# Kernel optimization log

Measured on AMD Instinct MI355X. Metric: run time of the kernel, lower is better.

## Reference

```python
"""One inference step (prompt group + sample group, shared weights) of a hybrid causal decoder layer.

Layer (pre-RMSNorm, plain residuals):
  x += 0.5 * SwiGLU_1(rms(x))                       (macaron half-step FFN)
  h  = rms(x); u = h @ w_in                           (single combined input projection)
  A: dilated sliding-window softmax attention, 3 head groups (window, dilation) =
     (128,1),(512,4),(2048,16), 4 heads x 128 each, ALiBi, keys gathered by stride,
     groups merged slot-wise by their softmax denominators -> (.., 4*128)
  B: gated DeltaNet, 8 heads, dk=dv=128, causal depthwise conv (width 4) on q/k/v,
     per-head decay, chunked exact form, gated head RMSNorm -> (.., 1024)
  x += (sig(gA) * (oA @ w_proj_a) + sig(gB) * (oB @ w_proj_b)) @ w_out
  x += 0.5 * SwiGLU_2(rms(x))
then a final RMSNorm.

Inputs: x_prompt (BATCH, SEQ, D_MODEL); x_sample (DEC_BATCH, DEC_SEQ, D_MODEL) at positions
PAST_LEN..PAST_LEN+DEC_SEQ-1; cache_kv_w128/w512/w2048 (DEPTH, DEC_BATCH, min(W, PAST_LEN), 2, 4, 128)
holding k/v of the last min(W, PAST_LEN) past positions per window group; state_conv
(DEPTH, DEC_BATCH, 3, 3072) pre-conv q/k/v rows; state_ssm (DEPTH, DEC_BATCH, 8, 128, 128).

Returns (y_prompt, y_sample,
  kv_w128_prompt (DEPTH, BATCH, min(128,SEQ), 2, 4, 128), kv_w512_prompt (.., min(512,SEQ), ..),
  kv_w2048_prompt (.., min(2048,SEQ), ..), conv_prompt (DEPTH, BATCH, 3, 3072),
  ssm_prompt (DEPTH, BATCH, 8, 128, 128),
  kv_w128_sample (DEPTH, DEC_BATCH, DEC_SEQ, 2, 4, 128), kv_w512_sample (same), kv_w2048_sample (same),
  conv_sample (DEPTH, DEC_BATCH, 3, 3072), ssm_sample (DEPTH, DEC_BATCH, 8, 128, 128)).
Window-buffer outputs hold the rows written this step (prompt: its last min(W,SEQ) rows;
sample: its DEC_SEQ new rows); conv/ssm outputs are the updated states.
"""
import math, functools
import jax, jax.numpy as jnp
from jax import lax

D_MODEL = 1024
BATCH = 4
SEQ = 4096
DEPTH = 1
DEC_BATCH = 128
DEC_SEQ = 4
PAST_LEN = 2048

A_GROUPS = ((128, 1), (512, 4), (2048, 16))
A_HEADS_PER_GROUP = 4
A_HEADS = 12
A_HEAD_DIM = 128
A_WIDTH = A_HEADS * A_HEAD_DIM
A_OUT = A_HEADS_PER_GROUP * A_HEAD_DIM
A_BLOCK = 128
G_HEADS = 8
G_DK = 128
G_DV = 128
G_QK = G_HEADS * G_DK
G_V = G_HEADS * G_DV
G_CONV_CH = 2 * G_QK + G_V
G_CONV = 4
G_CHUNK = 64
N_BRANCH = 2
D_FF = 2816
NORM_EPS = 1e-6
IN_SIZES = (A_WIDTH, A_WIDTH, A_WIDTH, G_CONV_CH, G_V, G_HEADS, G_HEADS, N_BRANCH * D_MODEL)
IN_WIDTH = 3 * A_WIDTH + G_CONV_CH + G_V + 2 * G_HEADS + N_BRANCH * D_MODEL


def _rms(x, w):
    xf = x.astype(jnp.float32)
    y = xf * lax.rsqrt(jnp.mean(xf * xf, axis=-1, keepdims=True) + NORM_EPS)
    return (y * w.astype(jnp.float32)).astype(x.dtype)


def _swiglu(x, w_gu, w_down):
    gate, up = jnp.split(x @ w_gu, 2, axis=-1)
    return (jax.nn.silu(gate) * up) @ w_down


def _split_cols(u, sizes):
    idx, acc = [], 0
    for s in sizes[:-1]:
        acc += s
        idx.append(acc)
    return jnp.split(u, idx, axis=-1)


def _alibi_slopes():
    return jnp.exp2(-8.0 * jnp.arange(1, A_HEADS + 1, dtype=jnp.float32) / A_HEADS)


def _dilated_prompt(q, k, v, window, dil, slopes):
    B, T, H, E = q.shape
    n = T // dil
    nb = -(-n // A_BLOCK)
    npad = nb * A_BLOCK
    wsub = window // dil

    def to_sub(a):
        a = a.reshape(B, n, dil, H, E).transpose(0, 2, 1, 3, 4)
        return jnp.pad(a, ((0, 0), (0, 0), (A_BLOCK, npad - n), (0, 0), (0, 0)))

    def band(a):
        a = to_sub(a)
        prev = a[:, :, :npad].reshape(B, dil, nb, A_BLOCK, H, E)
        cur = a[:, :, A_BLOCK:].reshape(B, dil, nb, A_BLOCK, H, E)
        return jnp.concatenate([prev, cur], axis=3)

    qs = to_sub(q)[:, :, A_BLOCK:].reshape(B, dil, nb, A_BLOCK, H, E)
    kb, vb = band(k), band(v)
    s = jnp.einsum('brnqhe,brnkhe->brnhqk', qs, kb, preferred_element_type=jnp.float32) * (E ** -0.5)
    qi = jnp.arange(A_BLOCK)[:, None]
    kj = jnp.arange(2 * A_BLOCK)[None, :]
    delta = A_BLOCK + qi - kj
    kpos = jnp.arange(nb)[:, None, None] * A_BLOCK + kj[None] - A_BLOCK
    valid = (delta >= 0) & (delta <= wsub) & (kpos >= 0)
    bias = -slopes.astype(jnp.float32)[:, None, None] * (dil * delta).astype(jnp.float32)
    s = jnp.where(valid[:, None], s + bias, -jnp.inf)
    m = jnp.max(s, axis=-1, keepdims=True)
    p = jnp.exp(s - m)
    den = jnp.sum(p, axis=-1)
    o = jnp.einsum('brnhqk,brnkhe->brnqhe', p, vb.astype(jnp.float32)) / jnp.swapaxes(den, -1, -2)[..., None]
    lse = jnp.swapaxes(m[..., 0] + jnp.log(den), -1, -2)
    o = o.reshape(B, dil, npad, H, E)[:, :, :n].transpose(0, 2, 1, 3, 4).reshape(B, T, H, E)
    lse = lse.reshape(B, dil, npad, H)[:, :, :n].transpose(0, 2, 1, 3).reshape(B, T, H)
    return o, lse


def _dilated_sample(q, k, v, kv_buf, window, dil, slopes):
    Bd, S, H, E = q.shape
    wb = kv_buf.shape[1]
    kc = jnp.concatenate([kv_buf[:, :, 0].astype(k.dtype), k], axis=1)
    vc = jnp.concatenate([kv_buf[:, :, 1].astype(v.dtype), v], axis=1)
    j = jnp.arange(window // dil + 1)
    idx = wb + jnp.arange(S)[:, None] - dil * j[None, :]
    valid = idx >= 0
    idx = jnp.maximum(idx, 0)
    kg = kc[:, idx]
    vg = vc[:, idx]
    s = jnp.einsum('bshe,bsjhe->bhsj', q, kg, preferred_element_type=jnp.float32) * (E ** -0.5)
    s = jnp.where(valid, s - slopes.astype(jnp.float32)[:, None, None] * (dil * j).astype(jnp.float32), -jnp.inf)
    m = jnp.max(s, axis=-1, keepdims=True)
    p = jnp.exp(s - m)
    den = jnp.sum(p, axis=-1)
    o = jnp.einsum('bhsj,bsjhe->bshe', p, vg.astype(jnp.float32)) / jnp.swapaxes(den, 1, 2)[..., None]
    lse = jnp.swapaxes(m[..., 0] + jnp.log(den), 1, 2)
    return o, lse


def _merge_groups(outs, lses, dtype):
    o = jnp.stack(outs, axis=0)
    w = jax.nn.softmax(jnp.stack(lses, axis=0), axis=0)
    o = jnp.sum(w[..., None] * o, axis=0)
    B, T = o.shape[:2]
    return o.reshape(B, T, A_OUT).astype(dtype)


def _group_heads(gi):
    return slice(gi * A_HEADS_PER_GROUP, (gi + 1) * A_HEADS_PER_GROUP)


def _attn_prompt(q, k, v, slopes):
    T = q.shape[1]
    outs, lses, rows = [], [], []
    for gi, (win, dil) in enumerate(A_GROUPS):
        hs = _group_heads(gi)
        kg, vg = k[:, :, hs], v[:, :, hs]
        o, l = _dilated_prompt(q[:, :, hs], kg, vg, win, dil, slopes[hs])
        keep = min(win, T)
        rows.append(jnp.stack([kg[:, T - keep:], vg[:, T - keep:]], axis=2))
        outs.append(o)
        lses.append(l)
    return _merge_groups(outs, lses, q.dtype), rows


def _attn_sample(q, k, v, bufs, slopes):
    outs, lses, rows = [], [], []
    for gi, (win, dil) in enumerate(A_GROUPS):
        hs = _group_heads(gi)
        kg, vg = k[:, :, hs], v[:, :, hs]
        o, l = _dilated_sample(q[:, :, hs], kg, vg, bufs[gi], win, dil, slopes[hs])
        rows.append(jnp.stack([kg, vg], axis=2))
        outs.append(o)
        lses.append(l)
    return _merge_groups(outs, lses, q.dtype), rows


def _short_conv(u, buf, w):
    T = u.shape[1]
    full = jnp.concatenate([buf, u], axis=1)
    y = full[:, :T] * w[0]
    for j in range(1, G_CONV):
        y = y + full[:, j:j + T] * w[j]
    return y, full[:, T:]


def _l2norm(x):
    return x * lax.rsqrt(jnp.sum(x * x, axis=-1, keepdims=True) + NORM_EPS)


def _gated_delta_chunked(q, k, v, g, beta, s0):
    B, T, H, _ = q.shape
    C = min(G_CHUNK, T)
    nc = -(-T // C)
    pad = nc * C - T

    def chunks(a):
        a = jnp.pad(a, ((0, 0), (0, pad)) + ((0, 0),) * (a.ndim - 2))
        a = a.reshape((B, nc, C) + a.shape[2:])
        return jnp.moveaxis(a, (1, 3), (0, 2))

    qc, kc, vc, gc, bc = (chunks(a) for a in (q, k, v, g, beta))
    gc = jnp.cumsum(gc, axis=-1)
    incl = jnp.tril(jnp.ones((C, C), bool))
    strict = jnp.tril(jnp.ones((C, C), bool), -1)
    decay = jnp.exp(jnp.where(incl, gc[..., :, None] - gc[..., None, :], -jnp.inf))
    kb = kc * bc[..., None]
    a_low = jnp.where(strict, jnp.einsum('nbhik,nbhjk->nbhij', kb, kc) * decay, 0.0)
    t_mat = a_low + jnp.eye(C, dtype=a_low.dtype)
    solve = functools.partial(lax.linalg.triangular_solve, left_side=True, lower=True, unit_diagonal=True)
    u = solve(t_mat, vc * bc[..., None])
    w = solve(t_mat, kb * jnp.exp(gc)[..., None])
    qk = jnp.einsum('nbhik,nbhjk->nbhij', qc, kc) * decay
    qg = qc * jnp.exp(gc)[..., None]
    kd = kc * jnp.exp(gc[..., -1:] - gc)[..., None]
    g_end = jnp.exp(gc[..., -1])

    def step(s, xs):
        u_i, w_i, qk_i, qg_i, kd_i, ge_i = xs
        v_new = u_i - jnp.einsum('bhck,bhkv->bhcv', w_i, s)
        o_i = jnp.einsum('bhck,bhkv->bhcv', qg_i, s) + jnp.einsum('bhcj,bhjv->bhcv', qk_i, v_new)
        s = s * ge_i[..., None, None] + jnp.einsum('bhck,bhcv->bhkv', kd_i, v_new)
        return s, o_i

    s_end, o = lax.scan(step, s0, (u, w, qk, qg, kd, g_end))
    o = jnp.transpose(o, (1, 0, 3, 2, 4)).reshape(B, nc * C, H, -1)[:, :T]
    return o, s_end


def _gated_deltanet(qkv, z, b_logit, a_logit, conv_buf, s0, conv_w, a_log, dt_bias, norm_w):
    B, T, _ = qkv.shape
    y, conv_new = _short_conv(qkv, conv_buf.astype(qkv.dtype), conv_w)
    y = jax.nn.silu(y.astype(jnp.float32))
    q, k, v = jnp.split(y, [G_QK, 2 * G_QK], axis=-1)
    q = _l2norm(q.reshape(B, T, G_HEADS, G_DK)) * (G_DK ** -0.5)
    k = _l2norm(k.reshape(B, T, G_HEADS, G_DK))
    v = v.reshape(B, T, G_HEADS, G_DV)
    beta = jax.nn.sigmoid(b_logit.astype(jnp.float32))
    g = -jnp.exp(a_log.astype(jnp.float32)) * jax.nn.softplus(a_logit.astype(jnp.float32) + dt_bias.astype(jnp.float32))
    o, s_new = _gated_delta_chunked(q, k, v, g, beta, s0.astype(jnp.float32))
    o = o * lax.rsqrt(jnp.mean(o * o, axis=-1, keepdims=True) + NORM_EPS) * norm_w.astype(jnp.float32)
    o = o * jax.nn.silu(z.astype(jnp.float32).reshape(B, T, G_HEADS, G_DV))
    return o.reshape(B, T, G_V).astype(qkv.dtype), conv_new, s_new


def _layer(x, attn_a, conv_buf, s0, norm_ffn1, w_ffn1_gu, w_ffn1_down, norm_mix, w_in, conv_w,
           gdn_a_log, gdn_dt_bias, gdn_norm, w_proj_a, w_proj_b, w_out, norm_ffn2, w_ffn2_gu, w_ffn2_down):
    B, T, _ = x.shape
    x = x + 0.5 * _swiglu(_rms(x, norm_ffn1), w_ffn1_gu, w_ffn1_down)
    h = _rms(x, norm_mix)
    qa, ka, va, qkv_b, z_b, b_b, a_b, gate = _split_cols(h @ w_in, IN_SIZES)
    heads = lambda t: t.reshape(B, T, A_HEADS, A_HEAD_DIM)
    o_a, kv_rows = attn_a(heads(qa), heads(ka), heads(va))
    o_b, conv_new, s_new = _gated_deltanet(qkv_b, z_b, b_b, a_b, conv_buf, s0, conv_w,
                                           gdn_a_log, gdn_dt_bias, gdn_norm)
    gt = jax.nn.sigmoid(gate.astype(jnp.float32))
    merged = (gt[..., :D_MODEL] * (o_a @ w_proj_a).astype(jnp.float32)
              + gt[..., D_MODEL:] * (o_b @ w_proj_b).astype(jnp.float32))
    x = x + merged.astype(x.dtype) @ w_out
    x = x + 0.5 * _swiglu(_rms(x, norm_ffn2), w_ffn2_gu, w_ffn2_down)
    return x, kv_rows, conv_new, s_new


def setup_inputs(seed: int = 0) -> dict:
    key = jax.random.key(seed)
    ks = jax.random.split(key, 24)
    f32 = jnp.float32
    nrm = lambda k, shape, scale: jax.random.normal(k, shape, f32) * scale
    gain = lambda k, shape: 1.0 + 0.02 * jax.random.normal(k, shape, f32)
    wins = [min(w, PAST_LEN) for (w, _) in A_GROUPS]
    kv_shape = lambda wb: (DEPTH, DEC_BATCH, wb, 2, A_HEADS_PER_GROUP, A_HEAD_DIM)
    dt = jnp.exp(jax.random.uniform(ks[14], (DEPTH, G_HEADS), f32, math.log(1e-3), math.log(0.1)))
    return {
        'x_prompt': nrm(ks[0], (BATCH, SEQ, D_MODEL), 1.0),
        'x_sample': nrm(ks[1], (DEC_BATCH, DEC_SEQ, D_MODEL), 1.0),
        'cache_kv_w128': nrm(ks[2], kv_shape(wins[0]), 1.0),
        'cache_kv_w512': nrm(ks[3], kv_shape(wins[1]), 1.0),
        'cache_kv_w2048': nrm(ks[4], kv_shape(wins[2]), 1.0),
        'state_conv': nrm(ks[5], (DEPTH, DEC_BATCH, G_CONV - 1, G_CONV_CH), 1.0),
        'state_ssm': nrm(ks[6], (DEPTH, DEC_BATCH, G_HEADS, G_DK, G_DV), 0.1),
        'norm_ffn1': gain(ks[7], (DEPTH, D_MODEL)),
        'w_ffn1_gu': nrm(ks[8], (DEPTH, D_MODEL, 2 * D_FF), D_MODEL ** -0.5),
        'w_ffn1_down': nrm(ks[9], (DEPTH, D_FF, D_MODEL), D_FF ** -0.5),
        'norm_mix': gain(ks[10], (DEPTH, D_MODEL)),
        'w_in': nrm(ks[11], (DEPTH, D_MODEL, IN_WIDTH), D_MODEL ** -0.5),
        'conv_w': nrm(ks[12], (DEPTH, G_CONV, G_CONV_CH), G_CONV ** -0.5),
        'gdn_a_log': jnp.log(jax.random.uniform(ks[13], (DEPTH, G_HEADS), f32, 1.0, 16.0)),
        'gdn_dt_bias': dt + jnp.log(-jnp.expm1(-dt)),
        'gdn_norm': gain(ks[15], (DEPTH, G_DV)),
        'w_proj_a': nrm(ks[16], (DEPTH, A_OUT, D_MODEL), A_OUT ** -0.5),
        'w_proj_b': nrm(ks[17], (DEPTH, G_V, D_MODEL), G_V ** -0.5),
        'w_out': nrm(ks[18], (DEPTH, D_MODEL, D_MODEL), D_MODEL ** -0.5),
        'norm_ffn2': gain(ks[19], (DEPTH, D_MODEL)),
        'w_ffn2_gu': nrm(ks[20], (DEPTH, D_MODEL, 2 * D_FF), D_MODEL ** -0.5),
        'w_ffn2_down': nrm(ks[21], (DEPTH, D_FF, D_MODEL), D_FF ** -0.5),
        'norm_out': gain(ks[22], (D_MODEL,)),
    }


def reference(x_prompt, x_sample, cache_kv_w128, cache_kv_w512, cache_kv_w2048, state_conv, state_ssm,
              norm_ffn1, w_ffn1_gu, w_ffn1_down, norm_mix, w_in, conv_w, gdn_a_log, gdn_dt_bias, gdn_norm,
              w_proj_a, w_proj_b, w_out, norm_ffn2, w_ffn2_gu, w_ffn2_down, norm_out):
    slopes = _alibi_slopes()
    xp, xs = x_prompt, x_sample
    bp = xp.shape[0]
    p_rows = [[], [], []]
    s_rows = [[], [], []]
    p_conv, p_ssm, s_conv, s_ssm = [], [], [], []
    for l in range(DEPTH):
        lw = (norm_ffn1[l], w_ffn1_gu[l], w_ffn1_down[l], norm_mix[l], w_in[l], conv_w[l],
              gdn_a_log[l], gdn_dt_bias[l], gdn_norm[l], w_proj_a[l], w_proj_b[l], w_out[l],
              norm_ffn2[l], w_ffn2_gu[l], w_ffn2_down[l])
        conv0 = jnp.zeros((bp, G_CONV - 1, G_CONV_CH), xp.dtype)
        ssm0 = jnp.zeros((bp, G_HEADS, G_DK, G_DV), jnp.float32)
        attn_p = functools.partial(_attn_prompt, slopes=slopes)
        xp, rows, cb, sb = _layer(xp, attn_p, conv0, ssm0, *lw)
        for gi in range(len(A_GROUPS)):
            p_rows[gi].append(rows[gi])
        p_conv.append(cb)
        p_ssm.append(sb)
        bufs = (cache_kv_w128[l], cache_kv_w512[l], cache_kv_w2048[l])
        attn_s = functools.partial(_attn_sample, bufs=bufs, slopes=slopes)
        xs, rows, cb, sb = _layer(xs, attn_s, state_conv[l], state_ssm[l], *lw)
        for gi in range(len(A_GROUPS)):
            s_rows[gi].append(rows[gi])
        s_conv.append(cb)
        s_ssm.append(sb)
    y_prompt = _rms(xp, norm_out)
    y_sample = _rms(xs, norm_out)
    return (y_prompt, y_sample,
            jnp.stack(p_rows[0]), jnp.stack(p_rows[1]), jnp.stack(p_rows[2]), jnp.stack(p_conv), jnp.stack(p_ssm),
            jnp.stack(s_rows[0]), jnp.stack(s_rows[1]), jnp.stack(s_rows[2]), jnp.stack(s_conv), jnp.stack(s_ssm))
```

## Files before the change

### kernel.hip

```cpp
#include <hip/hip_runtime.h>
#include <cstdio>
#include <cstdint>
#define MK_N_LAUNCHES 1
namespace pg8 {
#define PG8_LAS __attribute__((address_space(3)))
typedef unsigned short bf16_t;
typedef short bf16x8 __attribute__((ext_vector_type(8)));
typedef float f32x4 __attribute__((ext_vector_type(4)));
typedef unsigned u32x4 __attribute__((ext_vector_type(4)));
constexpr int BM = 256, BK = 64, HALF = 128, HTB = HALF * BK * 2  , STAGE_BYTES = 8 * HTB, NXCD = 8, WGM = 8;

__host__ __device__ __forceinline__ int lds_byte(int r, int c) { const int st = (r >> 4) * 2 + (c >> 5), rr = r & 15, cc = c & 31, ob = rr * 64 + cc * 2; return st * 1024 + (ob ^ (((ob >> 9) & 1) << 5)); }
__host__ __device__ __forceinline__ void stage_rc(int b, int& R, int& C) { const int st = b / 1024, sb = b % 1024, swz = sb ^ (((sb >> 9) & 1) << 5); R = (st >> 1) * 16 + swz / 64; C = (st & 1) * 32 + (swz % 64) / 2; }
__host__ __device__ __forceinline__ int perm32(int rho) { const int n = rho >> 4, i = rho & 15; return 8 * (i >> 2) + 4 * n + (i & 3); }

struct Unit { int pm, pn; };
struct Gemm { const bf16_t* A; const bf16_t* Bt; int M, N, K; };
struct StaticOrder {
    int nM, nN, nwg, G, c;
    __host__ __device__ void init(int M, int N, int G_, int c_) { nM = M / BM; nN = N / BM; nwg = nM * nN; G = G_; c = c_; }
    __host__ __device__ bool next(int i, Unit& u) const {
        const long L = (long)i * G + c; if (L >= nwg) return false;
        int wgid = (int)L; { const int q = nwg / NXCD, r = nwg % NXCD, xcd = wgid % NXCD, off = wgid / NXCD; wgid = (xcd < r ? xcd * (q + 1) : r * (q + 1) + (xcd - r) * q) + off; }
        const int nig = WGM * nN, gid = wgid / nig, fm = gid * WGM, gsz = (nM - fm) < WGM ? (nM - fm) : WGM;
        u.pm = fm + ((wgid % nig) % gsz); u.pn = (wgid % nig) / gsz; return true;
    }
    __device__ __forceinline__ void a_ready(const Unit&) const {}
    __device__ __forceinline__ void done(const Unit&) const {}
};
__device__ __forceinline__ unsigned cvt_pk_bf16(float lo, float hi) { unsigned r; asm volatile("v_cvt_pk_bf16_f32 %0, %1, %2" : "=v"(r) : "v"(lo), "v"(hi)); return r; }
typedef float f32x2 __attribute__((ext_vector_type(2)));
template <class Epi, class Sched, bool ALIGN_EPI = false, bool SP2 = false>
__device__ __forceinline__ void gemm_phase(PG8_LAS unsigned char* lds, const Gemm g, const Sched& S, const Epi& E) {
    const int tid = threadIdx.x, wid = __builtin_amdgcn_readfirstlane(tid >> 6), lane = tid & 63, wr = wid >> 2, wc = wid & 3, fr = lane & 15, fq = lane >> 4;
    const int K = g.K, nt = K / BK;
    unsigned voffA[2], voffB[2];
#pragma unroll
    for (int i = 0; i < 2; ++i) { int R, C; stage_rc(tid * 16 + i * 8192, R, C); const int Rb = Epi::PERM ? ((R & ~31) + perm32(R & 31)) : R;
        voffA[i] = (unsigned)(R * K + C) * 2u; voffB[i] = (unsigned)(Rb * K + C) * 2u; }
    const size_t kstep = (size_t)(BK * 2);
    const size_t hstep = (size_t)HALF * K * 2;
    const size_t tstep = 2 * hstep;
    const unsigned ldsw = (unsigned)wid * 1024u;
    const int aoff = lds_byte(wr * 64 + fr, fq * 8), boff = lds_byte(wc * 32 + fr, fq * 8);
#define PG8_SA(b, h) (((b) * 2 + (h)) * HTB)
#define PG8_SB(b, h) ((4 + (b) * 2 + (h)) * HTB)
#define PG8_STAGE(bufoff, gbase, voff) do { _Pragma("unroll") for (int _i = 0; _i < 2; ++_i) \
        __builtin_amdgcn_global_load_lds((const unsigned*)((const char*)(gbase) + (voff)[_i]), (PG8_LAS unsigned*)(lds + (bufoff) + ldsw + _i * 8192), 16, 0, 0); } while (0)
#define PG8_LDA(dst, b, h) do { _Pragma("unroll") for (int m = 0; m < 4; ++m) _Pragma("unroll") for (int k = 0; k < 2; ++k) dst[m][k] = *(const PG8_LAS bf16x8*)(lds + PG8_SA(b, h) + aoff + m * 2048 + k * 1024); } while (0)
#define PG8_LDB(dst, b, h) do { _Pragma("unroll") for (int n = 0; n < 2; ++n) _Pragma("unroll") for (int k = 0; k < 2; ++k) dst[n][k] = *(const PG8_LAS bf16x8*)(lds + PG8_SB(b, h) + boff + n * 2048 + k * 1024); } while (0)
#define PG8_MMA(ai, bj, At, Bt) do { __builtin_amdgcn_s_setprio(1); _Pragma("unroll") for (int m = 0; m < 4; ++m) _Pragma("unroll") for (int n = 0; n < 2; ++n) _Pragma("unroll") for (int k = 0; k < 2; ++k) \
        acc[ai][bj][m][n] = __builtin_amdgcn_mfma_f32_16x16x32_bf16(Bt[n][k], At[m][k], acc[ai][bj][m][n], 0, 0, 0); __builtin_amdgcn_s_setprio(0); } while (0)
#define PG8_WAIT_V(n) asm volatile("s_waitcnt vmcnt(" #n ")" ::: "memory")
#define PG8_WAIT_L(n) asm volatile("s_waitcnt lgkmcnt(" #n ")" ::: "memory")
#define PG8_BAR __builtin_amdgcn_s_barrier()
#define PG8_SCHED __builtin_amdgcn_sched_barrier(0)
    Unit cur, nxt; int ui = 0;
    if (!S.next(0, cur)) return;
    f32x4 acc[2][2][4][2];
#pragma unroll
    for (int a = 0; a < 2; ++a)
#pragma unroll
        for (int b = 0; b < 2; ++b)
#pragma unroll
            for (int m = 0; m < 4; ++m)
#pragma unroll
                for (int n = 0; n < 2; ++n) acc[a][b][m][n] = (f32x4){0.f, 0.f, 0.f, 0.f};
    bf16x8 At[4][2], B0[2][2], B1[2][2];
    const char* cA = (const char*)g.A + (size_t)cur.pm * tstep; const char* cB = (const char*)g.Bt + (size_t)cur.pn * tstep;
    S.a_ready(cur);
    if constexpr (SP2) {
        PG8_STAGE(PG8_SB(0, 0), cB, voffB); PG8_STAGE(PG8_SB(0, 1), cB + hstep, voffB); PG8_STAGE(PG8_SA(0, 0), cA, voffA); PG8_STAGE(PG8_SA(0, 1), cA + hstep, voffA);
        if (wr == 1) PG8_BAR;
        PG8_WAIT_V(2); PG8_BAR;
        PG8_STAGE(PG8_SB(1, 0), cB + kstep, voffB); PG8_STAGE(PG8_SA(1, 0), cA + kstep, voffA); PG8_STAGE(PG8_SB(1, 1), cB + hstep + kstep, voffB);
        PG8_WAIT_V(6); PG8_BAR;
    } else {
        PG8_STAGE(PG8_SB(0, 0), cB, voffB); PG8_STAGE(PG8_SA(0, 0), cA, voffA); PG8_STAGE(PG8_SB(0, 1), cB + hstep, voffB); PG8_STAGE(PG8_SA(0, 1), cA + hstep, voffA);
        if (wr == 1) PG8_BAR;
        PG8_WAIT_V(4); PG8_BAR;
        PG8_STAGE(PG8_SB(1, 0), cB + kstep, voffB); PG8_STAGE(PG8_SA(1, 0), cA + kstep, voffA); PG8_STAGE(PG8_SB(1, 1), cB + hstep + kstep, voffB);
        PG8_WAIT_V(6); PG8_BAR;
    }
    for (;;) {
        const bool has_next = S.next(ui + 1, nxt);
        const char* nA = has_next ? (const char*)g.A + (size_t)nxt.pm * tstep : cA; const char* nB = has_next ? (const char*)g.Bt + (size_t)nxt.pn * tstep : cB;
        for (int t = 0; t < nt; t += 2) {
            const bool last = (t == nt - 2);
            const char* a1 = cA + (size_t)(t + 1) * kstep;
            const char* a2 = last ? nA : cA + (size_t)(t + 2) * kstep; const char* b2 = last ? nB : cB + (size_t)(t + 2) * kstep;
            const char* a3 = a2 + kstep; const char* b3 = b2 + kstep;
            if (last && has_next) S.a_ready(nxt);
            if constexpr (SP2) {
            PG8_LDB(B0, 0, 0); PG8_LDB(B1, 0, 1); PG8_SCHED; PG8_LDA(At, 0, 0); PG8_STAGE(PG8_SA(1, 1), a1 + hstep, voffA);
            PG8_WAIT_V(8); PG8_WAIT_L(0); PG8_BAR; PG8_MMA(0, 0, At, B0); PG8_MMA(0, 1, At, B1); PG8_BAR; PG8_SCHED;
            PG8_LDA(At, 0, 1); PG8_STAGE(PG8_SB(0, 0), b2, voffB); PG8_STAGE(PG8_SB(0, 1), b2 + hstep, voffB); PG8_STAGE(PG8_SA(0, 0), a2, voffA);
            PG8_WAIT_V(8); PG8_WAIT_L(0); PG8_BAR; PG8_MMA(1, 0, At, B0); PG8_MMA(1, 1, At, B1); PG8_BAR; PG8_SCHED;
            PG8_LDB(B0, 1, 0); PG8_LDB(B1, 1, 1); PG8_SCHED; PG8_LDA(At, 1, 0); PG8_STAGE(PG8_SA(0, 1), a2 + hstep, voffA);
            PG8_WAIT_V(8); PG8_WAIT_L(0); PG8_BAR; PG8_MMA(0, 0, At, B0); PG8_MMA(0, 1, At, B1); PG8_BAR; PG8_SCHED;
            PG8_LDA(At, 1, 1); PG8_STAGE(PG8_SB(1, 0), b3, voffB); PG8_STAGE(PG8_SB(1, 1), b3 + hstep, voffB); PG8_STAGE(PG8_SA(1, 0), a3, voffA);
            PG8_WAIT_V(8); PG8_WAIT_L(0); PG8_BAR; PG8_MMA(1, 0, At, B0); PG8_MMA(1, 1, At, B1); PG8_BAR; PG8_SCHED;
            } else {
            PG8_LDB(B0, 0, 0); PG8_SCHED; PG8_LDA(At, 0, 0); PG8_STAGE(PG8_SA(1, 1), a1 + hstep, voffA);
            PG8_WAIT_L(8); PG8_BAR; PG8_WAIT_L(0); PG8_MMA(0, 0, At, B0); PG8_BAR; PG8_SCHED;
            PG8_LDB(B1, 0, 1); PG8_STAGE(PG8_SB(0, 0), b2, voffB);
            PG8_BAR; PG8_WAIT_L(0); PG8_MMA(0, 1, At, B1); PG8_BAR;
            PG8_LDA(At, 0, 1); PG8_STAGE(PG8_SA(0, 0), a2, voffA);
            PG8_BAR; PG8_WAIT_L(0); PG8_MMA(1, 0, At, B0); PG8_BAR; PG8_SCHED;
            PG8_STAGE(PG8_SB(0, 1), b2 + hstep, voffB);
            PG8_WAIT_V(6); PG8_BAR; PG8_MMA(1, 1, At, B1); PG8_BAR;
            PG8_LDB(B0, 1, 0); PG8_SCHED; PG8_LDA(At, 1, 0); PG8_STAGE(PG8_SA(0, 1), a2 + hstep, voffA);
            PG8_WAIT_L(8); PG8_BAR; PG8_WAIT_L(0); PG8_MMA(0, 0, At, B0); PG8_BAR; PG8_SCHED;
            PG8_LDB(B1, 1, 1); PG8_STAGE(PG8_SB(1, 0), b3, voffB);
            PG8_BAR; PG8_WAIT_L(0); PG8_MMA(0, 1, At, B1); PG8_BAR;
            PG8_LDA(At, 1, 1); PG8_STAGE(PG8_SA(1, 0), a3, voffA);
            PG8_BAR; PG8_WAIT_L(0); PG8_MMA(1, 0, At, B0); PG8_BAR; PG8_SCHED;
            PG8_STAGE(PG8_SB(1, 1), b3 + hstep, voffB);
            PG8_WAIT_V(6); PG8_BAR; PG8_MMA(1, 1, At, B1); PG8_BAR;
            }
        }
        if constexpr (ALIGN_EPI) { if (wr == 0) PG8_BAR; }
        if constexpr (!Epi::AFTER_DRAIN) { E(acc, cur, wr, wc, fr, fq); S.done(cur); }
        if (!has_next) break;
#pragma unroll
        for (int a = 0; a < 2; ++a)
#pragma unroll
            for (int b = 0; b < 2; ++b)
#pragma unroll
                for (int m = 0; m < 4; ++m)
#pragma unroll
                    for (int n = 0; n < 2; ++n) acc[a][b][m][n] = (f32x4){0.f, 0.f, 0.f, 0.f};
        cur = nxt; cA = nA; cB = nB; ++ui;
        if constexpr (ALIGN_EPI) { if (wr == 1) PG8_BAR; }
    }
    PG8_WAIT_V(0);
    if constexpr (!ALIGN_EPI) { if (wr == 0) PG8_BAR; }
    PG8_BAR;
    if constexpr (Epi::AFTER_DRAIN) { E.fused(acc, cur, wr, wc, fr, fq, lds, wid, lane); S.done(cur); }
#undef PG8_SA
#undef PG8_SB
#undef PG8_STAGE
#undef PG8_LDA
#undef PG8_LDB
#undef PG8_MMA
#undef PG8_WAIT_V
#undef PG8_WAIT_L
#undef PG8_BAR
#undef PG8_SCHED
}
}

constexpr int D = 1024, MP = 16384, MS = 512, MT = MP + MS, FF = 2816, NGU = 2 * FF;
constexpr int SEQ = 4096, NB = 4, DB = 128, DS = 4;
constexpr int NIN = 10768, NINP = 11008;
constexpr int U_QA = 0, U_KA = 1536, U_VA = 3072, U_QKVB = 4608, U_Z = 7680, U_GATE = 8704, U_BA = 10752;
constexpr float EPS = 1e-6f;

namespace pg8 {
typedef unsigned u32x2 __attribute__((ext_vector_type(2)));
__device__ __forceinline__ float sigm(float x) { return __builtin_amdgcn_rcpf(1.f + __expf(-x)); }
__device__ __forceinline__ float bf2f(unsigned short b) { return __uint_as_float(((unsigned)b) << 16); }
__device__ __forceinline__ float bflo(unsigned w) { return __uint_as_float(w << 16); }
__device__ __forceinline__ float bfhi(unsigned w) { return __uint_as_float(w & 0xffff0000u); }

struct EpiSwiglu {
    static constexpr bool PERM = true, AFTER_DRAIN = false;
    bf16_t* O; const float* rs; int mode;
    __device__ __forceinline__ void operator()(const f32x4 (&acc)[2][2][4][2], const Unit& u, int wr, int wc, int fr, int fq) const {
        const int row0 = u.pm * BM + wr * 64 + fr, col0 = u.pn * 128 + wc * 32 + 8 * fq;
#pragma unroll
        for (int ai = 0; ai < 2; ++ai)
#pragma unroll
            for (int m = 0; m < 4; ++m) {
                const int row = row0 + ai * HALF + m * 16;
                float r = rs[row]; if (mode) r = rsqrtf(r * (1.0f / D) + EPS);
                float o[8];
#pragma unroll
                for (int n = 0; n < 2; ++n)
#pragma unroll
                    for (int j = 0; j < 4; ++j) { const float g = acc[ai][0][m][n][j] * r, up = acc[ai][1][m][n][j] * r; o[4 * n + j] = g * sigm(g) * up; }
                u32x4 w; w.x = cvt_pk_bf16(o[0], o[1]); w.y = cvt_pk_bf16(o[2], o[3]); w.z = cvt_pk_bf16(o[4], o[5]); w.w = cvt_pk_bf16(o[6], o[7]);
                *(u32x4*)(O + (size_t)row * FF + col0) = w;
            }
    }
};
struct EpiResid {
    static constexpr bool PERM = false, AFTER_DRAIN = false;
    const float* base; const float* base2; float* out; bf16_t* xb; float* ssq; float scale;
    __device__ __forceinline__ void operator()(const f32x4 (&acc)[2][2][4][2], const Unit& u, int wr, int wc, int fr, int fq) const {
        const int row0 = u.pm * BM + wr * 64 + fr, col0 = u.pn * BM + wc * 32 + 4 * fq;
        const float* base = (u.pm * BM < MP) ? this->base : base2;
#pragma unroll
        for (int ai = 0; ai < 2; ++ai)
#pragma unroll
            for (int m = 0; m < 4; ++m) {
                const int row = row0 + ai * HALF + m * 16; const size_t off = (size_t)row * D + col0; float s = 0.f;
#pragma unroll
                for (int bj = 0; bj < 2; ++bj)
#pragma unroll
                    for (int n = 0; n < 2; ++n) {
                        const f32x4 b = *(const f32x4*)(base + off + bj * HALF + n * 16); const f32x4 v = b + acc[ai][bj][m][n] * scale;
                        *(f32x4*)(out + off + bj * HALF + n * 16) = v;
                        if (xb) { u32x2 w; w.x = cvt_pk_bf16(v[0], v[1]); w.y = cvt_pk_bf16(v[2], v[3]); *(u32x2*)(xb + off + bj * HALF + n * 16) = w; }
                        s += (v[0] * v[0] + v[1] * v[1]) + (v[2] * v[2] + v[3] * v[3]);
                    }
                s += __shfl_xor(s, 16); s += __shfl_xor(s, 32);
                if (fq == 0) atomicAdd(ssq + row, s);
            }
    }
};
template <int MODE> struct EpiResidB {
    static constexpr bool PERM = true, AFTER_DRAIN = false;
    const float* basef; const float* basef2; const bf16_t* baseb; bf16_t* outb; float* outf; float* ssq; float scale;
    __device__ __forceinline__ void operator()(const f32x4 (&acc)[2][2][4][2], const Unit& u, int wr, int wc, int fr, int fq) const {
        const int row0 = u.pm * BM + wr * 64 + fr, col0 = u.pn * BM + wc * 32 + 8 * fq;
        const float* bf = (u.pm * BM < MP) ? basef : basef2;
#pragma unroll
        for (int ai = 0; ai < 2; ++ai)
#pragma unroll
            for (int m = 0; m < 4; ++m) {
                const int row = row0 + ai * HALF + m * 16; float s = 0.f;
#pragma unroll
                for (int bj = 0; bj < 2; ++bj) {
                    const size_t off = (size_t)row * D + col0 + bj * HALF; f32x4 b0, b1;
                    if (MODE == 0) { b0 = *(const f32x4*)(bf + off); b1 = *(const f32x4*)(bf + off + 4); }
                    else { const u32x4 p = *(const u32x4*)(baseb + off); b0 = (f32x4){bflo(p.x), bfhi(p.x), bflo(p.y), bfhi(p.y)}; b1 = (f32x4){bflo(p.z), bfhi(p.z), bflo(p.w), bfhi(p.w)}; }
                    const f32x4 v0 = b0 + acc[ai][bj][m][0] * scale, v1 = b1 + acc[ai][bj][m][1] * scale;
                    if (MODE == 2) { *(f32x4*)(outf + off) = v0; *(f32x4*)(outf + off + 4) = v1; }
                    else { u32x4 w; w.x = cvt_pk_bf16(v0[0], v0[1]); w.y = cvt_pk_bf16(v0[2], v0[3]); w.z = cvt_pk_bf16(v1[0], v1[1]); w.w = cvt_pk_bf16(v1[2], v1[3]); *(u32x4*)(outb + off) = w; }
                    s += ((v0[0] * v0[0] + v0[1] * v0[1]) + (v0[2] * v0[2] + v0[3] * v0[3])) + ((v1[0] * v1[0] + v1[1] * v1[1]) + (v1[2] * v1[2] + v1[3] * v1[3]));
                }
                s += __shfl_xor(s, 16); s += __shfl_xor(s, 32);
                if (fq == 0) atomicAdd(ssq + row, s);
            }
    }
};
struct EpiU {
    static constexpr bool PERM = true, AFTER_DRAIN = false;
    bf16_t* U; float* BA; const float* ssq;
    __device__ __forceinline__ void operator()(const f32x4 (&acc)[2][2][4][2], const Unit& u, int wr, int wc, int fr, int fq) const {
        const int row0 = u.pm * BM + wr * 64 + fr, col0 = u.pn * BM + wc * 32 + 8 * fq;
        const bool ba = (u.pn * BM == U_BA);
#pragma unroll
        for (int ai = 0; ai < 2; ++ai)
#pragma unroll
            for (int m = 0; m < 4; ++m) {
                const int row = row0 + ai * HALF + m * 16; const float r = rsqrtf(ssq[row] * (1.0f / D) + EPS);
                if (!ba) {
#pragma unroll
                    for (int bj = 0; bj < 2; ++bj) { const f32x4 v0 = acc[ai][bj][m][0] * r, v1 = acc[ai][bj][m][1] * r;
                        u32x4 w; w.x = cvt_pk_bf16(v0[0], v0[1]); w.y = cvt_pk_bf16(v0[2], v0[3]); w.z = cvt_pk_bf16(v1[0], v1[1]); w.w = cvt_pk_bf16(v1[2], v1[3]);
                        *(u32x4*)(U + (size_t)row * NINP + col0 + bj * HALF) = w; }
                } else if (wc == 0 && fq < 2) {
                    *(f32x4*)(BA + (size_t)row * 16 + 8 * fq) = acc[ai][0][m][0] * r; *(f32x4*)(BA + (size_t)row * 16 + 8 * fq + 4) = acc[ai][0][m][1] * r;
                }
            }
    }
};
template <int SECOND> struct EpiGate {
    static constexpr bool PERM = true, AFTER_DRAIN = false;
    const bf16_t* U; const bf16_t* M1; bf16_t* O;
    __device__ __forceinline__ void operator()(const f32x4 (&acc)[2][2][4][2], const Unit& u, int wr, int wc, int fr, int fq) const {
        const int row0 = u.pm * BM + wr * 64 + fr, col0 = u.pn * BM + wc * 32 + 8 * fq;
#pragma unroll
        for (int ai = 0; ai < 2; ++ai)
#pragma unroll
            for (int m = 0; m < 4; ++m) {
                const int row = row0 + ai * HALF + m * 16;
#pragma unroll
                for (int bj = 0; bj < 2; ++bj) {
                    const int col = col0 + bj * HALF;
                    const u32x4 g = *(const u32x4*)(U + (size_t)row * NINP + U_GATE + SECOND * D + col);
                    float o[8]; const f32x4 a0 = acc[ai][bj][m][0], a1 = acc[ai][bj][m][1];
                    o[0] = sigm(bflo(g.x)) * a0[0]; o[1] = sigm(bfhi(g.x)) * a0[1]; o[2] = sigm(bflo(g.y)) * a0[2]; o[3] = sigm(bfhi(g.y)) * a0[3];
                    o[4] = sigm(bflo(g.z)) * a1[0]; o[5] = sigm(bfhi(g.z)) * a1[1]; o[6] = sigm(bflo(g.w)) * a1[2]; o[7] = sigm(bfhi(g.w)) * a1[3];
                    if (SECOND) { const u32x4 p = *(const u32x4*)(M1 + (size_t)row * D + col);
                        o[0] += bflo(p.x); o[1] += bfhi(p.x); o[2] += bflo(p.y); o[3] += bfhi(p.y); o[4] += bflo(p.z); o[5] += bfhi(p.z); o[6] += bflo(p.w); o[7] += bfhi(p.w); }
                    u32x4 w; w.x = cvt_pk_bf16(o[0], o[1]); w.y = cvt_pk_bf16(o[2], o[3]); w.z = cvt_pk_bf16(o[4], o[5]); w.w = cvt_pk_bf16(o[6], o[7]);
                    *(u32x4*)(O + (size_t)row * D + col) = w;
                }
            }
    }
};
}

#define GAS __attribute__((address_space(1)))
#define LAS __attribute__((address_space(3)))
typedef unsigned short bf16;
typedef unsigned v4u __attribute__((ext_vector_type(4)));
typedef unsigned v2u __attribute__((ext_vector_type(2)));
typedef float f32x4 __attribute__((ext_vector_type(4)));
typedef float f32x2 __attribute__((ext_vector_type(2)));
typedef short bf16x8 __attribute__((ext_vector_type(8)));
typedef short bf16x4 __attribute__((ext_vector_type(4)));
typedef GAS unsigned gu32;
#define RLX_AGENT __ATOMIC_RELAXED, __HIP_MEMORY_SCOPE_AGENT
#define LDS_WAIT() asm volatile("s_waitcnt lgkmcnt(0)" ::: "memory")
#define VM_WAIT() asm volatile("s_waitcnt vmcnt(0)" ::: "memory")
__device__ __forceinline__ unsigned f2bf(float f) { unsigned u = __builtin_bit_cast(unsigned, f); return (u + 0x7fffu + ((u >> 16) & 1u)) >> 16; }
typedef __bf16 bf16x2_t __attribute__((ext_vector_type(2)));
__device__ __forceinline__ unsigned pk2(float lo, float hi) { const bf16x2_t v = __builtin_convertvector((f32x2){lo, hi}, bf16x2_t); return __builtin_bit_cast(unsigned, v); }
__device__ __forceinline__ float bf2f(unsigned short b) { return __uint_as_float(((unsigned)b) << 16); }
__device__ __forceinline__ float bflo(unsigned w) { return __uint_as_float(w << 16); }
__device__ __forceinline__ float bfhi(unsigned w) { return __uint_as_float(w & 0xffff0000u); }
__device__ __forceinline__ float sigm(float x) { return __builtin_amdgcn_rcpf(1.f + __expf(-x)); }
__device__ __forceinline__ float siluf(float x) { return x * __builtin_amdgcn_rcpf(1.f + __expf(-x)); }
__device__ __forceinline__ float wave_sum(float v) {
#pragma unroll
    for (int o = 1; o < 64; o <<= 1) v += __shfl_xor(v, o);
    return v;
}
__device__ __forceinline__ float wave_max(float v) {
#pragma unroll
    for (int o = 1; o < 64; o <<= 1) v = fmaxf(v, __shfl_xor(v, o));
    return v;
}
template <int CTRL> __device__ __forceinline__ float dpp_f(float v) { return __builtin_bit_cast(float, __builtin_amdgcn_update_dpp(0, __builtin_bit_cast(int, v), CTRL, 0xf, 0xf, true)); }
__device__ __forceinline__ float row_sum16(float v) { v += dpp_f<0xB1>(v); v += dpp_f<0x4E>(v); v += dpp_f<0x141>(v); v += dpp_f<0x140>(v); return v; }
__device__ __forceinline__ f32x4 mfma16(bf16x8 a, bf16x8 b, f32x4 c) { return __builtin_amdgcn_mfma_f32_16x16x32_bf16(a, b, c, 0, 0, 0); }
__device__ __forceinline__ bf16x8 pack8(f32x4 a, f32x4 b) {
    v4u w; w.x = pk2(a[0], a[1]); w.y = pk2(a[2], a[3]); w.z = pk2(b[0], b[1]); w.w = pk2(b[2], b[3]); return __builtin_bit_cast(bf16x8, w);
}
#define WG_BARRIER() do { asm volatile("s_waitcnt lgkmcnt(0)" ::: "memory"); __builtin_amdgcn_s_barrier(); asm volatile("" ::: "memory"); } while (0)
#define XB_TMO      128
#define XB_XCNT(j)  (256  + 64 * (j))
#define XB_XSUB(j)  (1280 + 64 * (j))
#define XB_XGEN(j)  (2304 + 64 * (j))
#define XB_TOP      3328
#define XB_TOPGEN   3392
#define XCD_BAR_WORDS 3456
#define XB_SPIN_CAP (1u << 18)

__device__ __forceinline__ unsigned xb_ld(unsigned* p)              { return __hip_atomic_load(p, __ATOMIC_RELAXED, __HIP_MEMORY_SCOPE_AGENT); }
__device__ __forceinline__ unsigned xb_add(unsigned* p, unsigned v) { return __hip_atomic_fetch_add(p, v, __ATOMIC_RELAXED, __HIP_MEMORY_SCOPE_AGENT); }
__device__ __forceinline__ unsigned xb_xcc_id() { return (unsigned)__builtin_amdgcn_s_getreg((3 << 11) | 20) & 0xFu; }
#define XB_SPIN(cond, bar) do { unsigned _sp = 0; while (cond) { __builtin_amdgcn_s_sleep(1); \
    if ((++_sp & 255u) == 0u) { if (xb_ld(&(bar)[XB_TMO])) break; if (_sp > XB_SPIN_CAP) { atomicAdd(&(bar)[XB_TMO], 1u); break; } } } } while (0)

struct XcdBarrier {
    unsigned* bar; unsigned x;
    volatile LAS unsigned* st;
};

__device__ __forceinline__ XcdBarrier xcd_barrier_post(unsigned* bar, volatile LAS unsigned* st) {
    XcdBarrier b; b.bar = bar; b.x = xb_xcc_id(); b.st = st;
    if (threadIdx.x == 0) (void)xb_add(&bar[XB_XCNT(b.x)], 1u);
    return b;
}
__device__ __forceinline__ void xcd_barrier_complete(unsigned* bar, unsigned x, unsigned& nloc, unsigned& nx) {
    const unsigned G = gridDim.x * gridDim.y * gridDim.z;
    unsigned sum, cnt, mine, sp = 0u;
    for (;;) {
        sum = 0u; cnt = 0u; mine = 0u;
#pragma unroll
        for (unsigned j = 0; j < 16; ++j) { const unsigned c = xb_ld(&bar[XB_XCNT(j)]); sum += c; cnt += (c > 0u) ? 1u : 0u; mine = (j == x) ? c : mine; }
        if (sum == G) break;
        __builtin_amdgcn_s_sleep(1);
        if ((++sp & 255u) == 0u) { if (xb_ld(&bar[XB_TMO])) break; if (sp > XB_SPIN_CAP) { atomicAdd(&bar[XB_TMO], 1u); break; } }
    }
    nloc = mine > 0u ? mine : 1u; nx = cnt > 0u ? cnt : 1u;
}

__device__ __forceinline__ void xcd_barrier(const XcdBarrier& b) {
    asm volatile("s_waitcnt vmcnt(0)" ::: "memory");
    __syncthreads();
    if (threadIdx.x == 0) {
        unsigned* bar = b.bar;
        __builtin_amdgcn_s_waitcnt(0);
        unsigned nloc = b.st[0], nx = b.st[1];
        if (nloc == 0u) { xcd_barrier_complete(bar, b.x, nloc, nx); b.st[0] = nloc; b.st[1] = nx; }
        const unsigned old = xb_add(&bar[XB_XSUB(b.x)], 1u);
        const unsigned gen = old / nloc;
        if (old + 1u == (gen + 1u) * nloc) {
            __builtin_amdgcn_fence(__ATOMIC_RELEASE, "agent");
            asm volatile("s_waitcnt vmcnt(0)" ::: "memory");
            const unsigned og = xb_add(&bar[XB_TOP], 1u);
            const unsigned tg = og / nx;
            if (og + 1u == (tg + 1u) * nx) xb_add(&bar[XB_TOPGEN], 1u);
            else XB_SPIN(xb_ld(&bar[XB_TOPGEN]) == tg, bar);
            __builtin_amdgcn_fence(__ATOMIC_ACQUIRE, "agent");
            xb_add(&bar[XB_XGEN(b.x)], 1u);
            asm volatile("s_waitcnt vmcnt(0)" ::: "memory");
        } else {
            XB_SPIN(xb_ld(&bar[XB_XGEN(b.x)]) == gen, bar);
            __builtin_amdgcn_fence(__ATOMIC_ACQUIRE, "agent");
            asm volatile("s_waitcnt vmcnt(0)" ::: "memory");
        }
    }
    __syncthreads();
}


constexpr size_t MiB = 1u << 20;
constexpr size_t al256(size_t x) { return (x + 255) & ~(size_t)255; }
constexpr size_t WS_CTL = 0, CTL_ZERO_BYTES = 1 * MiB;
constexpr size_t WS_W1A = 1 * MiB;
constexpr size_t WS_W1B = WS_W1A + (size_t)NGU * D * 2;
constexpr size_t WS_WIN = WS_W1B + (size_t)D * FF * 2;
constexpr size_t WS_WPA = WS_WIN + (size_t)NINP * D * 2;
constexpr size_t WS_WPB = WS_WPA + (size_t)D * 512 * 2;
constexpr size_t WS_WOUT = WS_WPB + (size_t)D * D * 2;
constexpr size_t WS_W2A = WS_WOUT + (size_t)D * D * 2;
constexpr size_t WS_W2B = WS_W2A + (size_t)NGU * D * 2;
constexpr size_t WS_XB = al256(WS_W2B + (size_t)D * FF * 2);
constexpr size_t WS_RSTD1 = WS_XB + (size_t)MT * D * 2;
constexpr size_t WS_ACT = al256(WS_RSTD1 + (size_t)MT * 4);
constexpr size_t WS_X1 = WS_ACT + (size_t)MT * FF * 2;
constexpr size_t WS_X1B = WS_X1 + (size_t)MT * D * 4;
constexpr size_t WS_U = WS_X1B + (size_t)MT * D * 2;
constexpr size_t WS_BA = WS_U + (size_t)MT * NINP * 2;
constexpr size_t REC_BYTES = 90112;
constexpr int NREC = NB * 8 * 64;
constexpr size_t WS_REC = WS_BA + (size_t)MT * 16 * 4;
constexpr size_t WS_GE = WS_REC + (size_t)NREC * REC_BYTES;
constexpr size_t WS_OB = al256(WS_GE + (size_t)NREC * 4);
constexpr size_t WS_OG = WS_OB + (size_t)MT * D * 2;
constexpr size_t WS_LSE = WS_OG + (size_t)MT * 1536 * 2;
constexpr size_t WS_OA = al256(WS_LSE + (size_t)MT * 12 * 4);
constexpr size_t WS_M1 = WS_OA + (size_t)MT * 512 * 2;
constexpr size_t WS_MG = WS_M1 + (size_t)MT * D * 2;
constexpr size_t WS_X2 = WS_MG + (size_t)MT * D * 2;
constexpr size_t WS_X2B = WS_X2 + (size_t)MT * D * 4;
constexpr size_t WS_END = WS_X2B + (size_t)MT * D * 2;
constexpr int CW_TMO = 0;
constexpr int CW_BAR = 4096;
constexpr int CW_Q = 8192;
constexpr int CW_SSQ2 = 16384, CW_SSQ3 = CW_SSQ2 + 17408, CW_SSQ4 = CW_SSQ3 + 17408;
static_assert((CW_SSQ4 + 17408) * 4 <= (int)CTL_ZERO_BYTES, "CTL words inside the memset region");

constexpr size_t O_Y = 0;
constexpr size_t O_KVP0 = (size_t)MT * D;
constexpr size_t O_KVP1 = O_KVP0 + 524288;
constexpr size_t O_KVP2 = O_KVP1 + 2097152;
constexpr size_t O_CONVP = O_KVP2 + 8388608;
constexpr size_t O_SSMP = O_CONVP + 36864;
constexpr size_t O_KVS0 = O_SSMP + 524288;
constexpr size_t O_KVS1 = O_KVS0 + 524288;
constexpr size_t O_KVS2 = O_KVS1 + 524288;
constexpr size_t O_CONVS = O_KVS2 + 524288;
constexpr size_t O_SSMS = O_CONVS + 1179648;
constexpr size_t O_END = O_SSMS + 16777216;

constexpr int NWAVES = 8;
constexpr int RING_OFF = 0;
constexpr int LDSCTL_OFF = 151552, MISC_OFF = LDSCTL_OFF + 320;
constexpr int LDS_BYTES = 155648;

struct Frame {
    LAS unsigned char* lds;
    LAS unsigned char* ldv;
    volatile LAS unsigned* MISC;
    gu32* ctl;
    int tid, lane, wave, G, bx;
    const float* const* in; float* out; unsigned char* ws;
};
#define IN_XP 0
#define IN_XS 1
#define IN_C128 2
#define IN_C512 3
#define IN_C2048 4
#define IN_SCONV 5
#define IN_SSSM 6
#define IN_NF1 7
#define IN_W1GU 8
#define IN_W1D 9
#define IN_NMIX 10
#define IN_WIN 11
#define IN_CONVW 12
#define IN_ALOG 13
#define IN_DTB 14
#define IN_GNORM 15
#define IN_WPA 16
#define IN_WPB 17
#define IN_WOUT 18
#define IN_NF2 19
#define IN_W2GU 20
#define IN_W2D 21
#define IN_NOUT 22

template <class Map>
__device__ __forceinline__ void p0_transpose_item(const float* W, int K, int N, bf16* WT, const float* gain, LAS float* scr, int item, int lane, Map map) {
    const int nblk = (N + 31) / 32, kb = item / nblk, nb = item % nblk, k0 = 64 * kb, n0 = 32 * nb;
    const int nc = n0 + (lane & 31); const bool okc = nc < N;
    float wv[32];
#pragma unroll
    for (int i = 0; i < 32; ++i) { const int kk = 2 * i + (lane >> 5); wv[i] = okc ? W[(size_t)(k0 + kk) * N + nc] : 0.f; }
    if (gain) {
#pragma unroll
        for (int i = 0; i < 32; ++i) wv[i] *= gain[k0 + 2 * i + (lane >> 5)]; }
#pragma unroll
    for (int i = 0; i < 32; ++i) scr[(2 * i + (lane >> 5)) * 33 + (lane & 31)] = wv[i];
    LDS_WAIT(); asm volatile("" ::: "memory");
    const int c = lane & 7;
#pragma unroll
    for (int j = 0; j < 4; ++j) { const int n = (lane >> 3) + 8 * j; const LAS float* s = scr + (8 * c) * 33 + n;
        v4u o; o.x = pk2(s[0 * 33], s[1 * 33]); o.y = pk2(s[2 * 33], s[3 * 33]); o.z = pk2(s[4 * 33], s[5 * 33]); o.w = pk2(s[6 * 33], s[7 * 33]);
        if (n0 + n < N) *(GAS v4u*)(WT + (size_t)map(n0 + n) * K + k0 + 8 * c) = o; }
    LDS_WAIT(); asm volatile("" ::: "memory");
}
struct MapId { __device__ __forceinline__ int operator()(int c) const { return c; } };
struct MapGU { __device__ __forceinline__ int operator()(int c) const { return c < FF ? 256 * (c >> 7) + (c & 127) : 256 * ((c - FF) >> 7) + 128 + ((c - FF) & 127); } };
struct MapIn { __device__ __forceinline__ int operator()(int c) const { return c < 8704 ? c : (c < 8720 ? U_BA + (c - 8704) : c - 16); } };

__device__ __forceinline__ void p0_prologue(Frame& F) {
    LAS float* scr = (LAS float*)(F.ldv + RING_OFF + F.wave * 16384);
    const int gw = F.bx * NWAVES + F.wave, NGW = F.G * NWAVES;
    bf16* W1A = (bf16*)(F.ws + WS_W1A); bf16* W1B = (bf16*)(F.ws + WS_W1B); bf16* WIN = (bf16*)(F.ws + WS_WIN); bf16* WPA = (bf16*)(F.ws + WS_WPA);
    bf16* WPB = (bf16*)(F.ws + WS_WPB); bf16* WOUT = (bf16*)(F.ws + WS_WOUT); bf16* W2A = (bf16*)(F.ws + WS_W2A); bf16* W2B = (bf16*)(F.ws + WS_W2B);
    constexpr int I_GU = (D / 64) * (NGU / 32), I_DN = (FF / 64) * (D / 32), I_IN = (D / 64) * ((NIN + 31) / 32), I_PA = (512 / 64) * (D / 32), I_DD = (D / 64) * (D / 32);
    constexpr int NITEMS = 2 * I_GU + 2 * I_DN + I_IN + I_PA + 2 * I_DD;
    for (int it = gw; it < NITEMS; it += NGW) {
        int r = it;
        if (r < I_GU) { p0_transpose_item(F.in[IN_W1GU], D, NGU, W1A, F.in[IN_NF1], scr, r, F.lane, MapGU()); continue; } r -= I_GU;
        if (r < I_GU) { p0_transpose_item(F.in[IN_W2GU], D, NGU, W2A, F.in[IN_NF2], scr, r, F.lane, MapGU()); continue; } r -= I_GU;
        if (r < I_DN) { p0_transpose_item(F.in[IN_W1D], FF, D, W1B, nullptr, scr, r, F.lane, MapId()); continue; } r -= I_DN;
        if (r < I_DN) { p0_transpose_item(F.in[IN_W2D], FF, D, W2B, nullptr, scr, r, F.lane, MapId()); continue; } r -= I_DN;
        if (r < I_IN) { p0_transpose_item(F.in[IN_WIN], D, NIN, WIN, F.in[IN_NMIX], scr, r, F.lane, MapIn()); continue; } r -= I_IN;
        if (r < I_PA) { p0_transpose_item(F.in[IN_WPA], 512, D, WPA, nullptr, scr, r, F.lane, MapId()); continue; } r -= I_PA;
        if (r < I_DD) { p0_transpose_item(F.in[IN_WPB], D, D, WPB, nullptr, scr, r, F.lane, MapId()); continue; } r -= I_DD;
        p0_transpose_item(F.in[IN_WOUT], D, D, WOUT, nullptr, scr, r, F.lane, MapId());
    }
    { const int gt = F.bx * 512 + F.tid, NT = F.G * 512; GAS v4u* z = (GAS v4u*)(WIN + (size_t)NIN * D);
      for (int i = gt; i < (NINP - NIN) * D / 8; i += NT) z[i] = (v4u){0u, 0u, 0u, 0u}; }
    bf16* XB = (bf16*)(F.ws + WS_XB); float* RSTD1 = (float*)(F.ws + WS_RSTD1);
    for (int m0 = gw; m0 < MT; m0 += 2 * NGW) {
        f32x4 v[2][4]; float s[2];
#pragma unroll
        for (int r = 0; r < 2; ++r) { const int m = m0 + r * NGW; s[r] = 0.f;
            if (m < MT) { const float* xrow = (m < MP) ? F.in[IN_XP] + (size_t)m * D : F.in[IN_XS] + (size_t)(m - MP) * D; const GAS f32x4* xr = (const GAS f32x4*)xrow + F.lane;
#pragma unroll
                for (int j = 0; j < 4; ++j) v[r][j] = xr[64 * j]; } }
#pragma unroll
        for (int r = 0; r < 2; ++r) { const int m = m0 + r * NGW;
            if (m < MT) {
#pragma unroll
                for (int j = 0; j < 4; ++j) s[r] += (v[r][j].x * v[r][j].x + v[r][j].y * v[r][j].y) + (v[r][j].z * v[r][j].z + v[r][j].w * v[r][j].w);
                float t = row_sum16(s[r]); t += __shfl_xor(t, 16); t += __shfl_xor(t, 32);
                GAS v2u* o8 = (GAS v2u*)(XB + (size_t)m * D) + F.lane;
#pragma unroll
                for (int j = 0; j < 4; ++j) { v2u w; w.x = pk2(v[r][j].x, v[r][j].y); w.y = pk2(v[r][j].z, v[r][j].w); o8[64 * j] = w; }
                if (F.lane == 0) RSTD1[m] = rsqrtf(t * (1.0f / D) + EPS); } }
    }
}

__device__ __forceinline__ void final_norm(Frame& F) {
    const int gw = F.bx * NWAVES + F.wave, NGW = F.G * NWAVES;
    const float* ssq = (const float*)(F.ctl + CW_SSQ4); const GAS f32x4* nw = (const GAS f32x4*)F.in[IN_NOUT] + F.lane;
    f32x4 g[4];
#pragma unroll
    for (int j = 0; j < 4; ++j) g[j] = nw[64 * j];
    for (int m = gw; m < MT; m += NGW) {
        const float r = rsqrtf(ssq[m] * (1.0f / D) + EPS);
        GAS f32x4* xr = (GAS f32x4*)(F.out + O_Y + (size_t)m * D) + F.lane;
#pragma unroll
        for (int j = 0; j < 4; ++j) { f32x4 v = xr[64 * j]; xr[64 * j] = v * r * g[j]; }
    }
}

template <int K>
__device__ __forceinline__ void skinny_partial(const bf16* A, const bf16* Bt, int r0, int c0, int w, int lane, LAS unsigned char* part) {
    const int m16 = lane & 15, kg = lane >> 4;
    f32x4 acc[2][4];
#pragma unroll
    for (int i = 0; i < 2; ++i)
#pragma unroll
        for (int j = 0; j < 4; ++j) acc[i][j] = (f32x4){0.f, 0.f, 0.f, 0.f};
    const bf16* ap = A + (size_t)(r0 + m16) * K + w * (K / 8) + 8 * kg; const bf16* bp = Bt + (size_t)(c0 + m16) * K + w * (K / 8) + 8 * kg;
#pragma unroll 4
    for (int kb = 0; kb < K / 256; ++kb) {
        bf16x8 a[2], bq[4];
#pragma unroll
        for (int i = 0; i < 2; ++i) a[i] = *(const GAS bf16x8*)(ap + (size_t)16 * i * K + 32 * kb);
#pragma unroll
        for (int j = 0; j < 4; ++j) bq[j] = *(const GAS bf16x8*)(bp + (size_t)16 * j * K + 32 * kb);
#pragma unroll
        for (int i = 0; i < 2; ++i)
#pragma unroll
            for (int j = 0; j < 4; ++j) acc[i][j] = mfma16(bq[j], a[i], acc[i][j]);
    }
#pragma unroll
    for (int i = 0; i < 2; ++i)
#pragma unroll
        for (int j = 0; j < 4; ++j) *(LAS f32x4*)(part + ((w * 8 + i * 4 + j) * 64 + lane) * 16) = acc[i][j];
}
__device__ __forceinline__ f32x4 skinny_reduce(const LAS unsigned char* part, int w, int lane) {
    f32x4 s = {0.f, 0.f, 0.f, 0.f};
#pragma unroll
    for (int p = 0; p < 8; ++p) s = s + *(const LAS f32x4*)(part + ((p * 8 + w) * 64 + lane) * 16);
    return s;
}
template <int K, int MODE>
__device__ __forceinline__ void skinny_resid(Frame& F, const bf16* A, const bf16* Bt, const float* basef, const bf16* baseb, bf16* outb, float* outf, float* ssq, float scale) {
    const int lane = F.lane, w = F.wave, m16 = lane & 15, kg = lane >> 4, wr = w >> 2, wc = w & 3;
    for (int t = F.bx; t < 256; t += F.G) {
        const int r0 = MP + 32 * (t >> 4), c0 = 64 * (t & 15);
        skinny_partial<K>(A, Bt, r0, c0, w, lane, F.ldv);
        WG_BARRIER();
        const f32x4 acc = skinny_reduce(F.ldv, w, lane);
        const int row = r0 + 16 * wr + m16;
        const size_t off = (size_t)row * D + c0 + 16 * wc + 4 * kg;
        f32x4 b;
        if (MODE == 0) b = *(const GAS f32x4*)(basef + off); else { const v2u p = *(const GAS v2u*)(baseb + off); b = (f32x4){bflo(p.x), bfhi(p.x), bflo(p.y), bfhi(p.y)}; }
        const f32x4 v = b + acc * scale;
        if (MODE == 2) *(GAS f32x4*)(outf + off) = v; else { v2u pk; pk.x = pk2(v[0], v[1]); pk.y = pk2(v[2], v[3]); *(GAS v2u*)(outb + off) = pk; }
        float s = (v[0] * v[0] + v[1] * v[1]) + (v[2] * v[2] + v[3] * v[3]);
        s += __shfl_xor(s, 16); s += __shfl_xor(s, 32);
        if (kg == 0) atomicAdd(ssq + row, s);
        WG_BARRIER();
    }
}
__device__ __forceinline__ void skinny_merge(Frame& F, const bf16* OA, const bf16* WPA, const bf16* OB, const bf16* WPB, const bf16* U, bf16* MG) {
    const int lane = F.lane, w = F.wave, m16 = lane & 15, kg = lane >> 4, wr = w >> 2, wc = w & 3;
    for (int t = F.bx; t < 256; t += F.G) {
        const int r0 = MP + 32 * (t >> 4), c0 = 64 * (t & 15);
        skinny_partial<512>(OA, WPA, r0, c0, w, lane, F.ldv);
        skinny_partial<D>(OB, WPB, r0, c0, w, lane, F.ldv + 65536);
        WG_BARRIER();
        const f32x4 aa = skinny_reduce(F.ldv, w, lane), ab = skinny_reduce(F.ldv + 65536, w, lane);
        const int row = r0 + 16 * wr + m16, col = c0 + 16 * wc + 4 * kg;
        const v2u ga = *(const GAS v2u*)(U + (size_t)row * NINP + U_GATE + col), gb = *(const GAS v2u*)(U + (size_t)row * NINP + U_GATE + D + col);
        v2u o; o.x = pk2(sigm(bflo(ga.x)) * aa[0] + sigm(bflo(gb.x)) * ab[0], sigm(bfhi(ga.x)) * aa[1] + sigm(bfhi(gb.x)) * ab[1]);
        o.y = pk2(sigm(bflo(ga.y)) * aa[2] + sigm(bflo(gb.y)) * ab[2], sigm(bfhi(ga.y)) * aa[3] + sigm(bfhi(gb.y)) * ab[3]);
        *(GAS v2u*)(MG + (size_t)row * D + col) = o;
        WG_BARRIER();
    }
}
__device__ __forceinline__ void skinny_ba(Frame& F, const bf16* X1B, const bf16* WIN, const float* ssq, float* BA) {
    const int lane = F.lane, m16 = lane & 15, kg = lane >> 4;
    for (int t = F.bx * NWAVES + F.wave; t < MT / 16; t += F.G * NWAVES) {
        const int row = 16 * t + m16;
        f32x4 acc = {0.f, 0.f, 0.f, 0.f}; { const bf16* ap = X1B + (size_t)row * D + 8 * kg; const bf16* bp = WIN + (size_t)(U_BA + m16) * D + 8 * kg;
#pragma unroll 16
            for (int kb = 0; kb < D / 32; ++kb) acc = mfma16(*(const GAS bf16x8*)(bp + 32 * kb), *(const GAS bf16x8*)(ap + 32 * kb), acc); }
        *(GAS f32x4*)(BA + (size_t)row * 16 + 4 * kg) = acc * rsqrtf(ssq[row] * (1.0f / D) + EPS);
    }
}

constexpr int GP_QR = 0, GP_KR = 17408, GP_KT = 34816, GP_KBG = 53248, GP_BVT = 71680, GP_GKK = 90112, GP_GQK = 107520, GP_TI = 124928, GP_TAB = 134144;
constexpr int GKP = 68;
__device__ __forceinline__ f32x4 mfma4(float a, float b, f32x4 c) { return __builtin_amdgcn_mfma_f32_16x16x4f32(a, b, c, 0, 0, 0); }
__device__ __forceinline__ f32x4 prod_ll(const LAS float* A, int ra, int ca, const LAS float* B, int rb, int cb, f32x4 c, int m16, int kg) {
    const f32x4 av = *(const LAS f32x4*)(A + (ra + m16) * GKP + ca + 4 * kg);
#pragma unroll
    for (int t = 0; t < 4; ++t) c = mfma4(av[t], B[(rb + 4 * kg + t) * GKP + cb + m16], c);
    return c;
}
__device__ __forceinline__ f32x4 prod_lr(const LAS float* A, int ra, int ca, f32x4 x, f32x4 c, int m16, int kg) {
    const f32x4 av = *(const LAS f32x4*)(A + (ra + m16) * GKP + ca + 4 * kg);
#pragma unroll
    for (int t = 0; t < 4; ++t) c = mfma4(av[t], x[t], c);
    return c;
}
__device__ __forceinline__ float softplusf(float x) { return x > 20.f ? x : log1pf(__expf(x)); }

struct PrepIn { v2u raw[19]; v4u zr0, zr1; f32x4 w0, w1, w2, w3; float bl, al; };
__device__ __forceinline__ void prep_fetch(Frame& F, int b, int h, int n, PrepIn& in) {
    const bf16* U = (const bf16*)(F.ws + WS_U); const float* BA = (const float*)(F.ws + WS_BA);
    const int tid = F.tid, row_base = b * SEQ + 64 * n;
    const int gz_t = tid >> 3, gz_c = (tid & 7) * 16;
    in.zr0 = *(const GAS v4u*)(U + (size_t)(row_base + gz_t) * NINP + U_Z + h * 128 + gz_c); in.zr1 = *(const GAS v4u*)(U + (size_t)(row_base + gz_t) * NINP + U_Z + h * 128 + gz_c + 8);
    const int cv_cq = tid & 31, cv_tq = (tid >> 5) & 3, cv_tensor = tid >> 7, cv_cw = cv_tensor * 1024 + h * 128 + 4 * cv_cq, cv_t0 = 16 * cv_tq;
    if (tid < 384) {
        in.w0 = *(const GAS f32x4*)(F.in[IN_CONVW] + cv_cw); in.w1 = *(const GAS f32x4*)(F.in[IN_CONVW] + 3072 + cv_cw); in.w2 = *(const GAS f32x4*)(F.in[IN_CONVW] + 2 * 3072 + cv_cw); in.w3 = *(const GAS f32x4*)(F.in[IN_CONVW] + 3 * 3072 + cv_cw);
#pragma unroll
        for (int i = 0; i < 19; ++i) { const int tok = 64 * n + cv_t0 - 3 + i; in.raw[i] = (v2u){0u, 0u}; if (tok >= 0) in.raw[i] = *(const GAS v2u*)(U + (size_t)(b * SEQ + tok) * NINP + U_QKVB + cv_cw); }
    }
    if (F.wave == 0) { in.bl = BA[(size_t)(row_base + F.lane) * 16 + h]; in.al = BA[(size_t)(row_base + F.lane) * 16 + 8 + h]; }
}
__device__ __forceinline__ void gdn_prep_unit(Frame& F, int b, int h, int n, PrepIn& in, bool has_next, int nb_, int nh_, int nn_) {
    LAS unsigned char* L = F.ldv;
    LAS float* TAB = (LAS float*)(L + GP_TAB);
    LAS float* GKK = (LAS float*)(L + GP_GKK);
    LAS float* GQK = (LAS float*)(L + GP_GQK);
    const bf16* U = (const bf16*)(F.ws + WS_U); const float* BA = (const float*)(F.ws + WS_BA);
    const int tid = F.tid, lane = F.lane, wave = F.wave;
    const int uidx = (b * 8 + h) * 64 + n;
    unsigned char* rec = F.ws + WS_REC + (size_t)uidx * REC_BYTES;
    const int row_base = b * SEQ + 64 * n;
    const int gz_t = tid >> 3, gz_c = (tid & 7) * 16;
    const int cv_cq = tid & 31, cv_tq = (tid >> 5) & 3, cv_tensor = tid >> 7, cv_c0 = 4 * cv_cq, cv_t0 = 16 * cv_tq;
    if (wave == 0) {
        const int t = lane; const float bl = in.bl, al = in.al;
        const float beta = sigm(bl); const float g = -__expf(F.in[IN_ALOG][h]) * softplusf(al + F.in[IN_DTB][h]);
        float gc = g;
#pragma unroll
        for (int o = 1; o < 64; o <<= 1) { const float v = __shfl_up(gc, o); if (lane >= o) gc += v; }
        const float gl = __shfl(gc, 63);
        TAB[t] = beta; TAB[64 + t] = gc; TAB[128 + t] = __expf(gc); TAB[192 + t] = __expf(gl - gc);
        if (lane == 0) ((float*)(F.ws + WS_GE))[uidx] = __expf(gl);
    }
    WG_BARRIER();
    if (tid < 384) {
        const int tensor = cv_tensor, c0 = cv_c0, t0 = cv_t0;
        f32x4 x[19];
#pragma unroll
        for (int i = 0; i < 19; ++i) x[i] = (f32x4){bflo(in.raw[i].x), bfhi(in.raw[i].x), bflo(in.raw[i].y), bfhi(in.raw[i].y)};
        const f32x4 w0 = in.w0, w1 = in.w1, w2 = in.w2, w3 = in.w3;
        unsigned tp[4][8];
#pragma unroll
        for (int i = 0; i < 16; ++i) { f32x4 y = w0 * x[i] + w1 * x[i + 1] + w2 * x[i + 2] + w3 * x[i + 3];
#pragma unroll
            for (int e = 0; e < 4; ++e) y[e] = siluf(y[e]);
            if (tensor == 2) y = y * TAB[t0 + i];
            if (tensor < 2) { v2u pk; pk.x = pk2(y[0], y[1]); pk.y = pk2(y[2], y[3]); *(LAS v2u*)(L + (tensor == 0 ? GP_QR : GP_KR) + (t0 + i) * 272 + 2 * c0) = pk; }
            if (tensor > 0) {
#pragma unroll
                for (int e = 0; e < 4; ++e) { const unsigned bq = f2bf(y[e]); if (i & 1) tp[e][i >> 1] |= bq << 16; else tp[e][i >> 1] = bq; } }
        }
        if (tensor > 0) {
#pragma unroll
            for (int e = 0; e < 4; ++e) { LAS unsigned char* dst = L + (tensor == 1 ? GP_KT : GP_BVT) + (c0 + e) * 144 + 2 * t0;
                *(LAS v4u*)dst = (v4u){tp[e][0], tp[e][1], tp[e][2], tp[e][3]}; *(LAS v4u*)(dst + 16) = (v4u){tp[e][4], tp[e][5], tp[e][6], tp[e][7]}; } }
    }
    WG_BARRIER();
    { const unsigned zi[8] = {in.zr0.x, in.zr0.y, in.zr0.z, in.zr0.w, in.zr1.x, in.zr1.y, in.zr1.z, in.zr1.w}; unsigned zo[8];
#pragma unroll
      for (int i = 0; i < 8; ++i) { const float za = bflo(zi[i]), zb = bfhi(zi[i]); const f32x2 nw2 = *(const GAS f32x2*)(F.in[IN_GNORM] + gz_c + 2 * i);
          zo[i] = pk2(za * sigm(za) * nw2[0], zb * sigm(zb) * nw2[1]); }
      *(GAS v4u*)(rec + 73728 + (gz_t * 128 + gz_c) * 2) = (v4u){zo[0], zo[1], zo[2], zo[3]}; *(GAS v4u*)(rec + 73728 + (gz_t * 128 + gz_c + 8) * 2) = (v4u){zo[4], zo[5], zo[6], zo[7]}; }
    if (has_next) prep_fetch(F, nb_, nh_, nn_, in);
    {
        const int m16 = lane & 15, kg = lane >> 4;
        for (int job = wave; job < 24; job += 8) {
            int kind, it, jt;
            if (job < 20) { kind = job >= 10; int j = job % 10; it = 0; while (j > it) { j -= it + 1; ++it; } jt = j; }
            else { kind = 2; it = jt = job - 20; }
            const int abase = (kind == 2 ? GP_QR : GP_KR) + (16 * (kind == 1 ? jt : it) + m16) * 272 + 16 * kg;
            const int bbase = (kind == 0 ? GP_KR : GP_QR) + (16 * (kind == 0 ? jt : it) + m16) * 272 + 16 * kg;
            f32x4 acc = {0.f, 0.f, 0.f, 0.f};
#pragma unroll
            for (int kb = 0; kb < 4; ++kb) { const bf16x8 a = *(const LAS bf16x8*)(L + abase + 64 * kb), bb = *(const LAS bf16x8*)(L + bbase + 64 * kb); acc = mfma16(a, bb, acc); }
            if (kind == 0) {
#pragma unroll
                for (int jj = 0; jj < 4; ++jj) GKK[(16 * it + 4 * kg + jj) * GKP + 16 * jt + m16] = acc[jj];
            } else if (kind == 1) {
                *(LAS f32x4*)(GQK + (16 * it + m16) * 68 + 16 * jt + 4 * kg) = acc;
            } else {
#pragma unroll
                for (int jj = 0; jj < 4; ++jj) if (4 * kg + jj == m16) TAB[576 + 16 * it + m16] = acc[jj];
            }
        }
    }
    WG_BARRIER();
    if (tid < 64) {
        const int t = tid; const float rk = rsqrtf(GKK[t * GKP + t] + EPS), rq = rsqrtf(TAB[576 + t] + EPS) * 0.08838834764831845f;
        TAB[256 + t] = rk; TAB[320 + t] = rq; TAB[384 + t] = rq * TAB[128 + t]; TAB[448 + t] = rk * TAB[192 + t]; TAB[512 + t] = rk * TAB[t] * TAB[128 + t];
    }
    WG_BARRIER();
    {
        for (int e = tid; e < 4096; e += 512) { const int i = e >> 6, j = e & 63;
            if (j < i) GKK[i * GKP + j] = TAB[i] * TAB[256 + i] * TAB[256 + j] * GKK[i * GKP + j] * __expf(TAB[64 + i] - TAB[64 + j]); }
        const int m16 = lane & 15, kg = lane >> 4;
        { const int it = wave >> 1, kb2 = wave & 1, i = 16 * it + m16; const float sc = TAB[320 + i], gi = TAB[64 + i];
          float o[8];
#pragma unroll
          for (int hlf = 0; hlf < 2; ++hlf) { const int j0 = 32 * kb2 + 16 * hlf + 4 * kg; const f32x4 g = *(const LAS f32x4*)(GQK + i * 68 + j0);
#pragma unroll
              for (int e = 0; e < 4; ++e) { const int j = j0 + e; o[4 * hlf + e] = (j <= i) ? sc * TAB[256 + j] * g[e] * __expf(gi - TAB[64 + j]) : 0.f; } }
          v4u w; w.x = pk2(o[0], o[1]); w.y = pk2(o[2], o[3]); w.z = pk2(o[4], o[5]); w.w = pk2(o[6], o[7]);
          *(GAS v4u*)(rec + 32768 + wave * 1024 + lane * 16) = w; }
#pragma unroll
        for (int r = 0; r < 2; ++r) { const int f = wave * 2 + r, mt = f >> 1, kb2 = f & 1, dk = 16 * mt + m16; float o[8];
#pragma unroll
            for (int hlf = 0; hlf < 2; ++hlf) { const int t0 = 32 * kb2 + 16 * hlf + 4 * kg; const v2u kk = *(const LAS v2u*)(L + GP_KT + dk * 144 + 2 * t0);
                o[4 * hlf + 0] = bflo(kk.x) * TAB[448 + t0]; o[4 * hlf + 1] = bfhi(kk.x) * TAB[448 + t0 + 1]; o[4 * hlf + 2] = bflo(kk.y) * TAB[448 + t0 + 2]; o[4 * hlf + 3] = bfhi(kk.y) * TAB[448 + t0 + 3]; }
            v4u w; w.x = pk2(o[0], o[1]); w.y = pk2(o[2], o[3]); w.z = pk2(o[4], o[5]); w.w = pk2(o[6], o[7]);
            *(GAS v4u*)(rec + 40960 + f * 1024 + lane * 16) = w; }
#pragma unroll
        for (int r = 0; r < 2; ++r) { const int f = wave * 2 + r, mtq = f >> 2, kb = f & 3, t = 16 * mtq + m16; const float sc = TAB[384 + t]; float o[8];
#pragma unroll
            for (int hlf = 0; hlf < 2; ++hlf) { const int d0 = 32 * kb + 16 * hlf + 4 * kg; const v2u qq = *(const LAS v2u*)(L + GP_QR + t * 272 + 2 * d0);
                o[4 * hlf + 0] = bflo(qq.x) * sc; o[4 * hlf + 1] = bfhi(qq.x) * sc; o[4 * hlf + 2] = bflo(qq.y) * sc; o[4 * hlf + 3] = bfhi(qq.y) * sc; }
            v4u w; w.x = pk2(o[0], o[1]); w.y = pk2(o[2], o[3]); w.z = pk2(o[4], o[5]); w.w = pk2(o[6], o[7]);
            *(GAS v4u*)(rec + ((4 + mtq) * 4 + kb) * 1024 + lane * 16) = w; }
        { const int dk = tid >> 2, t0 = (tid & 3) * 16; const v4u a = *(const LAS v4u*)(L + GP_KT + dk * 144 + 2 * t0), bq = *(const LAS v4u*)(L + GP_KT + dk * 144 + 2 * t0 + 16);
          const unsigned wi[8] = {a.x, a.y, a.z, a.w, bq.x, bq.y, bq.z, bq.w}; unsigned wo[8];
#pragma unroll
          for (int i = 0; i < 8; ++i) wo[i] = pk2(bflo(wi[i]) * TAB[512 + t0 + 2 * i], bfhi(wi[i]) * TAB[512 + t0 + 2 * i + 1]);
          *(LAS v4u*)(L + GP_KBG + dk * 144 + 2 * t0) = (v4u){wo[0], wo[1], wo[2], wo[3]}; *(LAS v4u*)(L + GP_KBG + dk * 144 + 2 * t0 + 16) = (v4u){wo[4], wo[5], wo[6], wo[7]}; }
    }
    WG_BARRIER();
    LAS float* TIF = GQK;
    {
        const int m16 = lane & 15, kg = lane >> 4;
        if (wave == 0) {
            const LAS float* Ab = GKK + (16 * kg) * GKP + 16 * kg; float r[16];
#pragma unroll
            for (int i = 0; i < 16; ++i) { int lo_ = m16; asm volatile("" : "+v"(lo_)); float a = (lo_ == i) ? 1.f : 0.f;
#pragma unroll
                for (int j4 = 0; j4 < (i + 3) / 4; ++j4) { const f32x4 av = *(const LAS f32x4*)(Ab + i * GKP + 4 * j4);
#pragma unroll
                    for (int e = 0; e < 4; ++e) { const int j = 4 * j4 + e; if (j < i) a -= av[e] * r[j]; } }
                r[i] = a; }
#pragma unroll
            for (int i = 0; i < 16; ++i) TIF[(16 * kg + i) * GKP + 16 * kg + m16] = r[i];
        }
        WG_BARRIER();
        const f32x4 z4 = {0.f, 0.f, 0.f, 0.f};
        if (wave < 3) { const int i = wave + 1, j = wave;
            f32x4 X = prod_ll(GKK, 16 * i, 16 * j, TIF, 16 * j, 16 * j, z4, m16, kg);
            f32x4 T = prod_lr(TIF, 16 * i, 16 * i, X, z4, m16, kg);
#pragma unroll
            for (int jj = 0; jj < 4; ++jj) TIF[(16 * i + 4 * kg + jj) * GKP + 16 * j + m16] = -T[jj]; }
        WG_BARRIER();
        if (wave < 2) { const int i = wave + 2, j = wave;
            f32x4 Y = prod_ll(GKK, 16 * i, 16 * j, TIF, 16 * j, 16 * j, z4, m16, kg);
            Y = prod_ll(GKK, 16 * i, 16 * (j + 1), TIF, 16 * (j + 1), 16 * j, Y, m16, kg);
            f32x4 T = prod_lr(TIF, 16 * i, 16 * i, Y, z4, m16, kg);
#pragma unroll
            for (int jj = 0; jj < 4; ++jj) TIF[(16 * i + 4 * kg + jj) * GKP + 16 * j + m16] = -T[jj]; }
        WG_BARRIER();
        if (wave == 0) {
            f32x4 Y = prod_ll(GKK, 48, 0, TIF, 0, 0, z4, m16, kg);
            Y = prod_ll(GKK, 48, 16, TIF, 16, 0, Y, m16, kg);
            Y = prod_ll(GKK, 48, 32, TIF, 32, 0, Y, m16, kg);
            f32x4 T = prod_lr(TIF, 48, 48, Y, z4, m16, kg);
#pragma unroll
            for (int jj = 0; jj < 4; ++jj) TIF[(48 + 4 * kg + jj) * GKP + m16] = -T[jj]; }
        WG_BARRIER();
        { const int row = tid >> 3, cg = tid & 7; v4u o = {0u, 0u, 0u, 0u};
          if ((cg >> 1) <= (row >> 4)) { const f32x4 a = *(const LAS f32x4*)(TIF + row * GKP + 8 * cg), c = *(const LAS f32x4*)(TIF + row * GKP + 8 * cg + 4);
              o.x = pk2(a[0], a[1]); o.y = pk2(a[2], a[3]); o.z = pk2(c[0], c[1]); o.w = pk2(c[2], c[3]); }
          *(LAS v4u*)(L + GP_TI + row * 144 + 16 * cg) = o; }
    }
    WG_BARRIER();
    {
        const int m16 = lane & 15, kg = lane >> 4;
#pragma unroll
        for (int it = 0; it < 4; ++it) {
            f32x4 au = {0.f, 0.f, 0.f, 0.f}, aw = {0.f, 0.f, 0.f, 0.f};
#pragma unroll
            for (int jb = 0; jb < 2; ++jb) {
                const bf16x8 ti = *(const LAS bf16x8*)(L + GP_TI + (16 * it + m16) * 144 + 64 * jb + 16 * kg);
                const bf16x8 bv = *(const LAS bf16x8*)(L + GP_BVT + (16 * wave + m16) * 144 + 64 * jb + 16 * kg);
                const bf16x8 kb = *(const LAS bf16x8*)(L + GP_KBG + (16 * wave + m16) * 144 + 64 * jb + 16 * kg);
                au = mfma16(ti, bv, au);
                aw = mfma16(kb, ti, aw);
            }
            v2u w; w.x = pk2(au[0], au[1]); w.y = pk2(au[2], au[3]);
            *(GAS v2u*)(rec + 57344 + ((wave * 4 + it) * 64 + lane) * 8) = w;
            v2u x; x.x = pk2(aw[0], aw[1]); x.y = pk2(aw[2], aw[3]);
            *(GAS v2u*)(rec + (it * 4 + (wave >> 1)) * 1024 + lane * 16 + (wave & 1) * 8) = x;
        }
    }
    WG_BARRIER();
}

constexpr int SC_BUF = 57344, SC_OT = 2 * SC_BUF, SC_OTB = 17408, SC_RED = SC_OT + 2 * SC_OTB;
static_assert(SC_RED + 2048 <= LDSCTL_OFF, "scan LDS map");
__device__ __forceinline__ void gdn_scan_chain(Frame& F, int bh) {
#ifdef NO_SCAN
    return;
#endif
    LAS unsigned char* L = F.ldv;
    const int tid = F.tid, lane = F.lane, w = F.wave, m16 = lane & 15, kg = lane >> 4;
    const int b = bh >> 3, h = bh & 7;
    const unsigned char* rec0 = F.ws + WS_REC + (size_t)(bh * 64) * REC_BYTES;
    if (w >= 4) {
        const int ht = tid - 256; bf16* OB = (bf16*)(F.ws + WS_OB);
        v4u st[14];
#pragma unroll
        for (int i = 0; i < 14; ++i) st[i] = *(const GAS v4u*)(rec0 + (size_t)(i * 256 + ht) * 16);
#pragma unroll
        for (int i = 0; i < 14; ++i) *(LAS v4u*)(L + (i * 256 + ht) * 16) = st[i];
#pragma unroll
        for (int i = 0; i < 14; ++i) st[i] = *(const GAS v4u*)(rec0 + REC_BYTES + (size_t)(i * 256 + ht) * 16);
        WG_BARRIER();
        for (int m = 0; m < 65; ++m) {
            if (m + 1 <= 63) { LAS unsigned char* nb = L + ((m + 1) & 1) * SC_BUF;
#pragma unroll
                for (int i = 0; i < 14; ++i) *(LAS v4u*)(nb + (i * 256 + ht) * 16) = st[i]; }
            if (m + 2 <= 63) { const unsigned char* rec = rec0 + (size_t)(m + 2) * REC_BYTES;
#pragma unroll
                for (int i = 0; i < 14; ++i) st[i] = *(const GAS v4u*)(rec + (size_t)(i * 256 + ht) * 16); }
            if (m >= 1) {
                const LAS unsigned char* ot = L + SC_OT + ((m - 1) & 1) * SC_OTB; const LAS float* RED = (const LAS float*)(L + SC_RED) + ((m - 1) & 1) * 256;
                const int row0 = b * SEQ + 64 * (m - 1); const unsigned char* gzt = rec0 + (size_t)(m - 1) * REC_BYTES + 73728;
                v4u gv[4];
#pragma unroll
                for (int r = 0; r < 4; ++r) gv[r] = *(const GAS v4u*)(gzt + (size_t)(ht + 256 * r) * 16);
#pragma unroll
                for (int r = 0; r < 4; ++r) { const int idx = ht + 256 * r, row = idx >> 4, ch = idx & 15;
                    const v4u ov = *(const LAS v4u*)(ot + row * 272 + ch * 16); const f32x4 r4 = *(const LAS f32x4*)(RED + row * 4);
                    const float rs = rsqrtf(((r4[0] + r4[1]) + (r4[2] + r4[3])) * (1.0f / 128.0f) + EPS);
                    v4u o; o.x = pk2(bflo(ov.x) * rs * bflo(gv[r].x), bfhi(ov.x) * rs * bfhi(gv[r].x)); o.y = pk2(bflo(ov.y) * rs * bflo(gv[r].y), bfhi(ov.y) * rs * bfhi(gv[r].y));
                    o.z = pk2(bflo(ov.z) * rs * bflo(gv[r].z), bfhi(ov.z) * rs * bfhi(gv[r].z)); o.w = pk2(bflo(ov.w) * rs * bflo(gv[r].w), bfhi(ov.w) * rs * bfhi(gv[r].w));
                    *(GAS v4u*)(OB + (size_t)(row0 + row) * D + h * 128 + ch * 8) = o; } }
            WG_BARRIER();
        }
    } else {
        const float* GE = (const float*)(F.ws + WS_GE) + bh * 64;
        f32x4 S[2][8], P[2][8];
#pragma unroll
        for (int hf = 0; hf < 2; ++hf)
#pragma unroll
            for (int i = 0; i < 8; ++i) { S[hf][i] = (f32x4){0.f, 0.f, 0.f, 0.f}; P[hf][i] = (f32x4){0.f, 0.f, 0.f, 0.f}; }
        WG_BARRIER();
        for (int m = 0; m < 65; ++m) {
            if (m <= 63) {
                const unsigned char* rec = rec0 + (size_t)m * REC_BYTES; const LAS unsigned char* buf = L + (m & 1) * SC_BUF;
                v2u ut[2][4];
#pragma unroll
                for (int hf = 0; hf < 2; ++hf)
#pragma unroll
                    for (int mt = 0; mt < 4; ++mt) ut[hf][mt] = *(const GAS v2u*)(rec + 57344 + (((2 * w + hf) * 4 + mt) * 64 + lane) * 8);
                const float ge = GE[m];
                bf16x8 Sb[2][4];
#pragma unroll
                for (int hf = 0; hf < 2; ++hf)
#pragma unroll
                    for (int kb = 0; kb < 4; ++kb) Sb[hf][kb] = pack8(S[hf][2 * kb], S[hf][2 * kb + 1]);
#pragma unroll
                for (int mt = 0; mt < 8; ++mt) { P[0][mt] = (f32x4){0.f, 0.f, 0.f, 0.f}; P[1][mt] = (f32x4){0.f, 0.f, 0.f, 0.f};
#pragma unroll
                    for (int kb = 0; kb < 4; ++kb) { const bf16x8 a = *(const LAS bf16x8*)(buf + (mt * 4 + kb) * 1024 + lane * 16); P[0][mt] = mfma16(a, Sb[0][kb], P[0][mt]); P[1][mt] = mfma16(a, Sb[1][kb], P[1][mt]); } }
                bf16x8 vb[2][2];
#pragma unroll
                for (int hf = 0; hf < 2; ++hf) { f32x4 vn[4];
#pragma unroll
                    for (int mt = 0; mt < 4; ++mt) { vn[mt][0] = bflo(ut[hf][mt].x) - P[hf][mt][0]; vn[mt][1] = bfhi(ut[hf][mt].x) - P[hf][mt][1]; vn[mt][2] = bflo(ut[hf][mt].y) - P[hf][mt][2]; vn[mt][3] = bfhi(ut[hf][mt].y) - P[hf][mt][3]; }
                    vb[hf][0] = pack8(vn[0], vn[1]); vb[hf][1] = pack8(vn[2], vn[3]); }
#pragma unroll
                for (int mt = 0; mt < 4; ++mt)
#pragma unroll
                    for (int kb2 = 0; kb2 < 2; ++kb2) { const bf16x8 a = *(const LAS bf16x8*)(buf + 32768 + (mt * 2 + kb2) * 1024 + lane * 16); P[0][4 + mt] = mfma16(a, vb[0][kb2], P[0][4 + mt]); P[1][4 + mt] = mfma16(a, vb[1][kb2], P[1][4 + mt]); }
#pragma unroll
                for (int mt = 0; mt < 8; ++mt) { S[0][mt] = S[0][mt] * ge; S[1][mt] = S[1][mt] * ge;
#pragma unroll
                    for (int kb2 = 0; kb2 < 2; ++kb2) { const bf16x8 a = *(const LAS bf16x8*)(buf + 40960 + (mt * 2 + kb2) * 1024 + lane * 16); S[0][mt] = mfma16(a, vb[0][kb2], S[0][mt]); S[1][mt] = mfma16(a, vb[1][kb2], S[1][mt]); } }
                LAS float* RED = (LAS float*)(L + SC_RED) + (m & 1) * 256; LAS unsigned char* ot = L + SC_OT + (m & 1) * SC_OTB;
#pragma unroll
                for (int mt = 0; mt < 4; ++mt)
#pragma unroll
                    for (int jj = 0; jj < 4; jj += 2) { const int t = 16 * mt + 4 * kg + jj;
#pragma unroll
                        for (int hf = 0; hf < 2; ++hf) { const unsigned pr = pk2(P[hf][4 + mt][jj], P[hf][4 + mt][jj + 1]);
                            *(LAS bf16*)(ot + t * 272 + (32 * w + 16 * hf + m16) * 2) = (bf16)(pr & 0xffffu); *(LAS bf16*)(ot + (t + 1) * 272 + (32 * w + 16 * hf + m16) * 2) = (bf16)(pr >> 16); } }
                float mine = 0.f;
#pragma unroll
                for (int mt = 0; mt < 4; ++mt)
#pragma unroll
                    for (int jj = 0; jj < 4; ++jj) { const float q = row_sum16(P[0][4 + mt][jj] * P[0][4 + mt][jj] + P[1][4 + mt][jj] * P[1][4 + mt][jj]); mine = (m16 == 4 * mt + jj) ? q : mine; }
                RED[(16 * (m16 >> 2) + 4 * kg + (m16 & 3)) * 4 + w] = mine;
            }
            WG_BARRIER();
        }
        float* so = F.out + O_SSMP + (size_t)bh * 16384;
#pragma unroll
        for (int hf = 0; hf < 2; ++hf)
#pragma unroll
            for (int mt = 0; mt < 8; ++mt)
#pragma unroll
                for (int jj = 0; jj < 4; ++jj) so[(16 * mt + 4 * kg + jj) * 128 + 32 * w + 16 * hf + m16] = S[hf][mt][jj];
    }
    WG_BARRIER();
}

__device__ __forceinline__ void gdn_sample_unit(Frame& F, int b, int h) {
    LAS float* L = (LAS float*)F.ldv;
    const int tid = F.tid, lane = F.lane, wave = F.wave;
    const bf16* U = (const bf16*)(F.ws + WS_U); const float* BA = (const float*)(F.ws + WS_BA);
    const int row0 = MP + 4 * b;
    const int dv = tid & 127, kq = tid >> 7;
    const float* S0 = F.in[IN_SSSM] + ((size_t)(b * 8 + h) * 128 + 32 * kq) * 128 + dv;
    float s[32];
#pragma unroll
    for (int i = 0; i < 32; ++i) s[i] = S0[(size_t)i * 128];
    LAS float* SC = L + 8704;
    if (tid < 4) { const float bl = BA[(size_t)(row0 + tid) * 16 + h], al = BA[(size_t)(row0 + tid) * 16 + 8 + h];
        SC[tid] = sigm(bl); SC[56 + tid] = -__expf(F.in[IN_ALOG][h]) * softplusf(al + F.in[IN_DTB][h]); }
    if (tid < 384) {
        const int tensor = tid >> 7, c = tid & 127, cw = tensor * 1024 + h * 128 + c, col = U_QKVB + cw;
        const float w0 = F.in[IN_CONVW][cw], w1 = F.in[IN_CONVW][3072 + cw], w2 = F.in[IN_CONVW][2 * 3072 + cw], w3 = F.in[IN_CONVW][3 * 3072 + cw];
        float x[7];
#pragma unroll
        for (int i = 0; i < 3; ++i) x[i] = F.in[IN_SCONV][((size_t)b * 3 + i) * 3072 + cw];
#pragma unroll
        for (int i = 0; i < 4; ++i) x[3 + i] = bf2f(U[(size_t)(row0 + i) * NINP + col]);
#pragma unroll
        for (int i = 0; i < 4; ++i) { const float v = w0 * x[i] + w1 * x[i + 1] + w2 * x[i + 2] + w3 * x[i + 3]; L[tensor * 512 + i * 128 + c] = siluf(v); }
    }
    WG_BARRIER();
    if (tid == 0) { float gc = 0.f;
#pragma unroll
        for (int i = 0; i < 4; ++i) { gc += SC[56 + i]; SC[4 + i] = gc; } SC[48] = __expf(gc); }
    { const int tensor = wave >> 2, s = wave & 3; const float a = L[tensor * 512 + s * 128 + lane], c2 = L[tensor * 512 + s * 128 + 64 + lane];
      const float ss = wave_sum(a * a + c2 * c2); if (lane == 0) SC[(tensor ? 8 : 12) + s] = rsqrtf(ss + EPS) * (tensor ? 1.f : 0.08838834764831845f); }
    WG_BARRIER();
#pragma unroll
    for (int r = 0; r < 4; ++r) { const int idx = 4 * wave + r, kind = idx >> 4, i = (idx >> 2) & 3, j = idx & 3;
        const LAS float* a = L + (kind ? 0 : 512) + i * 128; const LAS float* c2 = L + 512 + j * 128;
        const float d = wave_sum(a[lane] * c2[lane] + a[64 + lane] * c2[64 + lane]);
        if (lane == 0) SC[16 + idx] = d * SC[(kind ? 12 : 8) + i] * SC[8 + j]; }
    WG_BARRIER();
    float beta[4], gc[4], Ti[4][4], qkm[4][4];
#pragma unroll
    for (int i = 0; i < 4; ++i) { beta[i] = SC[i]; gc[i] = SC[4 + i]; }
    const float ge = SC[48];
    {
        float A[4][4];
#pragma unroll
        for (int i = 0; i < 4; ++i)
#pragma unroll
            for (int j = 0; j < 4; ++j) { const float dec = __expf(gc[i] - gc[j]); A[i][j] = (j < i) ? beta[i] * SC[16 + 4 * i + j] * dec : 0.f; qkm[i][j] = (j <= i) ? SC[32 + 4 * i + j] * dec : 0.f; }
#pragma unroll
        for (int i = 0; i < 4; ++i)
#pragma unroll
            for (int c = 0; c < 4; ++c) { float v = (i == c) ? 1.f : 0.f;
#pragma unroll
                for (int j = 0; j < 4; ++j) if (j < i) v -= A[i][j] * Ti[j][c];
                Ti[i][c] = v; }
    }
    { const int c = tid & 127, i = tid >> 7; float wv = 0.f, uv = 0.f;
#pragma unroll
      for (int j = 0; j < 4; ++j) { wv += Ti[i][j] * beta[j] * __expf(gc[j]) * SC[8 + j] * L[512 + j * 128 + c]; uv += Ti[i][j] * beta[j] * L[1024 + j * 128 + c]; }
      L[1536 + i * 128 + c] = wv; L[3072 + i * 128 + c] = uv;
      L[2048 + i * 128 + c] = L[i * 128 + c] * SC[12 + i] * __expf(gc[i]);
      L[2560 + i * 128 + c] = L[512 + i * 128 + c] * SC[8 + i] * __expf(gc[3] - gc[i]); }
    WG_BARRIER();
    float pw[4] = {0.f, 0.f, 0.f, 0.f}, pq[4] = {0.f, 0.f, 0.f, 0.f};
#pragma unroll
    for (int i = 0; i < 32; ++i)
#pragma unroll
        for (int c = 0; c < 4; ++c) { pw[c] += L[1536 + c * 128 + 32 * kq + i] * s[i]; pq[c] += L[2048 + c * 128 + 32 * kq + i] * s[i]; }
#pragma unroll
    for (int c = 0; c < 4; ++c) { L[3584 + (c * 4 + kq) * 128 + dv] = pw[c]; L[3584 + ((4 + c) * 4 + kq) * 128 + dv] = pq[c]; }
    WG_BARRIER();
    float vn[4], oo[4];
#pragma unroll
    for (int c = 0; c < 4; ++c) { const float ws_ = (L[3584 + (c * 4 + 0) * 128 + dv] + L[3584 + (c * 4 + 1) * 128 + dv]) + (L[3584 + (c * 4 + 2) * 128 + dv] + L[3584 + (c * 4 + 3) * 128 + dv]);
        vn[c] = L[3072 + c * 128 + dv] - ws_; }
#pragma unroll
    for (int c = 0; c < 4; ++c) { float o = (L[3584 + ((4 + c) * 4 + 0) * 128 + dv] + L[3584 + ((4 + c) * 4 + 1) * 128 + dv]) + (L[3584 + ((4 + c) * 4 + 2) * 128 + dv] + L[3584 + ((4 + c) * 4 + 3) * 128 + dv]);
#pragma unroll
        for (int j = 0; j < 4; ++j) o += qkm[c][j] * vn[j];
        oo[c] = o; }
    float* SO = F.out + O_SSMS + ((size_t)(b * 8 + h) * 128 + 32 * kq) * 128 + dv;
#pragma unroll
    for (int i = 0; i < 32; ++i) { float v = ge * s[i];
#pragma unroll
        for (int c = 0; c < 4; ++c) v += L[2560 + c * 128 + 32 * kq + i] * vn[c];
        SO[(size_t)i * 128] = v; }
    LAS float* RED = L + 8768;
    if (kq == 0) {
#pragma unroll
        for (int c = 0; c < 4; ++c) { const float q = wave_sum(oo[c] * oo[c]); if (lane == 0) RED[c * 2 + wave] = q; }
    }
    WG_BARRIER();
    if (kq == 0) {
        bf16* OB = (bf16*)(F.ws + WS_OB); const float nw = F.in[IN_GNORM][dv];
#pragma unroll
        for (int c = 0; c < 4; ++c) { const float rs = rsqrtf((RED[c * 2] + RED[c * 2 + 1]) * (1.0f / 128.0f) + EPS);
            const float z = bf2f(U[(size_t)(row0 + c) * NINP + U_Z + h * 128 + dv]);
            OB[(size_t)(row0 + c) * D + h * 128 + dv] = (bf16)f2bf(oo[c] * rs * nw * (z * sigm(z))); }
    }
    WG_BARRIER();
}

__device__ __forceinline__ void copy_map(Frame& F, int c, size_t& src, float*& dst) {
    constexpr int C0 = 65536, C1 = 262144, C2 = 1048576, CS = 65536, CCP = 4608;
    int r = c, srow, scol;
    if (r < C0 + C1 + C2) {
        int g, kl; if (r < C0) { g = 0; kl = 7; dst = F.out + O_KVP0; } else if (r < C0 + C1) { r -= C0; g = 1; kl = 9; dst = F.out + O_KVP1; } else { r -= C0 + C1; g = 2; kl = 11; dst = F.out + O_KVP2; }
        const int e8 = r & 15, hh = (r >> 4) & 3, kv = (r >> 6) & 1, rr = (r >> 7) & ((1 << kl) - 1), bb = r >> (7 + kl);
        srow = bb * SEQ + SEQ - (1 << kl) + rr; scol = (kv ? U_VA : U_KA) + (g * 4 + hh) * 128 + e8 * 8; dst += (size_t)r * 8;
    } else if ((r -= C0 + C1 + C2) < 3 * CS) {
        const int g = r >> 16; r &= 65535; dst = F.out + (g == 0 ? O_KVS0 : (g == 1 ? O_KVS1 : O_KVS2)) + (size_t)r * 8;
        const int e8 = r & 15, hh = (r >> 4) & 3, kv = (r >> 6) & 1, ss = (r >> 7) & 3, bb = r >> 9;
        srow = MP + 4 * bb + ss; scol = (kv ? U_VA : U_KA) + (g * 4 + hh) * 128 + e8 * 8;
    } else if ((r -= 3 * CS) < CCP) {
        const int ch8 = r % 384, i = (r / 384) % 3, bb = r / 1152; dst = F.out + O_CONVP + (size_t)r * 8;
        srow = bb * SEQ + SEQ - 3 + i; scol = U_QKVB + ch8 * 8;
    } else {
        r -= CCP; const int ch8 = r % 384, i = (r / 384) % 3, bb = r / 1152; dst = F.out + O_CONVS + (size_t)r * 8;
        srow = MP + 4 * bb + 1 + i; scol = U_QKVB + ch8 * 8;
    }
    src = (size_t)srow * NINP + scol;
}
__device__ __forceinline__ void copy_outputs(Frame& F) {
    const bf16* U = (const bf16*)(F.ws + WS_U);
    const int gt = F.bx * 512 + F.tid, NT = F.G * 512;
    constexpr int TOT = 65536 + 262144 + 1048576 + 3 * 65536 + 4608 + 147456;
    for (int c0 = gt; c0 < TOT; c0 += 4 * NT) {
        v4u v[4]; float* dst[4];
#pragma unroll
        for (int k = 0; k < 4; ++k) { const int c = c0 + k * NT; dst[k] = nullptr; v[k] = (v4u){0u, 0u, 0u, 0u}; if (c < TOT) { size_t so; copy_map(F, c, so, dst[k]); v[k] = *(const GAS v4u*)(U + so); } }
#pragma unroll
        for (int k = 0; k < 4; ++k) if (dst[k]) { *(GAS f32x4*)dst[k] = (f32x4){bflo(v[k].x), bfhi(v[k].x), bflo(v[k].y), bfhi(v[k].y)}; *(GAS f32x4*)(dst[k] + 4) = (f32x4){bflo(v[k].z), bfhi(v[k].z), bflo(v[k].w), bfhi(v[k].w)}; }
    }
}

constexpr int AT_K = 0, AT_V = 69632;
__device__ __forceinline__ int at_off(int row, int ch) { return 256 * row + 16 * (ch ^ (((row & 3) << 2) | ((row >> 2) & 3))); }
__device__ __forceinline__ void tr_read10(unsigned a, bf16x4 (&lo)[5], bf16x4 (&hi)[5]) {
    asm volatile("ds_read_b64_tr_b16 %0, %10\n\tds_read_b64_tr_b16 %1, %10 offset:4096\n\tds_read_b64_tr_b16 %2, %10 offset:8192\n\tds_read_b64_tr_b16 %3, %10 offset:12288\n\t"
                 "ds_read_b64_tr_b16 %4, %10 offset:16384\n\tds_read_b64_tr_b16 %5, %10 offset:20480\n\tds_read_b64_tr_b16 %6, %10 offset:24576\n\tds_read_b64_tr_b16 %7, %10 offset:28672\n\t"
                 "ds_read_b64_tr_b16 %8, %10 offset:32768\n\tds_read_b64_tr_b16 %9, %10 offset:36864\n\ts_waitcnt lgkmcnt(0)"
                 : "=&v"(lo[0]), "=&v"(hi[0]), "=&v"(lo[1]), "=&v"(hi[1]), "=&v"(lo[2]), "=&v"(hi[2]), "=&v"(lo[3]), "=&v"(hi[3]), "=&v"(lo[4]), "=&v"(hi[4]) : "v"(a) : "memory"); }

__device__ __forceinline__ void attn_prompt_unit(Frame& F, int unit) {
#ifdef NO_PATTN
    return;
#endif
    LAS unsigned char* L = F.ldv;
    const int tid = F.tid, lane = F.lane, w = F.wave, m16 = lane & 15, kg = lane >> 4;
    const bf16* U = (const bf16*)(F.ws + WS_U); bf16* OG = (bf16*)(F.ws + WS_OG); float* LSE = (float*)(F.ws + WS_LSE);
    const int h = unit & 3, rb = (unit >> 2) & 31, b = (unit >> 7) & 3, g = unit >> 9;
    const int dil = g == 0 ? 1 : (g == 1 ? 4 : 16), nb = 32 / dil, r = rb / nb, blk = rb % nb, hh = g * 4 + h;
    const float slope = exp2f(-8.0f * (float)(hh + 1) / 12.0f) * (float)dil;
    { LAS unsigned char* Ls = F.lds;
#pragma unroll 1
      for (int it = 0; it < 8; ++it) { const int i = tid + 512 * it, row = i >> 4, chp = i & 15, ch = chp ^ (((row & 3) << 2) | ((row >> 2) & 3));
          if (blk > 0 || it >= 4) { const size_t gr = (size_t)(b * SEQ + (blk * 128 + row - 128) * dil + r) * NINP;
              __builtin_amdgcn_global_load_lds((const unsigned*)(U + gr + U_KA + hh * 128 + ch * 8), (LAS unsigned*)(Ls + AT_K + (it * 512 + w * 64) * 16), 16, 0, 0);
              __builtin_amdgcn_global_load_lds((const unsigned*)(U + gr + U_VA + hh * 128 + ch * 8), (LAS unsigned*)(Ls + AT_V + (it * 512 + w * 64) * 16), 16, 0, 0);
          } else { *(LAS v4u*)(L + AT_K + i * 16) = (v4u){0u, 0u, 0u, 0u}; *(LAS v4u*)(L + AT_V + i * 16) = (v4u){0u, 0u, 0u, 0u}; } }
      if (tid < 256) { *(LAS v4u*)(L + AT_K + (4096 + tid) * 16) = (v4u){0u, 0u, 0u, 0u}; *(LAS v4u*)(L + AT_V + (4096 + tid) * 16) = (v4u){0u, 0u, 0u, 0u}; } }
    const int qi = 16 * w + m16; const size_t qrow = (size_t)(b * SEQ + (blk * 128 + qi) * dil + r);
    bf16x8 qf[4];
#pragma unroll
    for (int kb = 0; kb < 4; ++kb) qf[kb] = *(const GAS bf16x8*)(U + qrow * NINP + U_QA + hh * 128 + 32 * kb + 8 * kg);
    asm volatile("s_waitcnt vmcnt(0)" ::: "memory");
    WG_BARRIER();
    f32x4 S[10];
    int kbase[4];
#pragma unroll
    for (int kb = 0; kb < 4; ++kb) kbase[kb] = AT_K + at_off(16 * w + m16, 4 * kb + kg);
#pragma unroll
    for (int kt = 0; kt < 10; ++kt) { S[kt] = (f32x4){0.f, 0.f, 0.f, 0.f};
#pragma unroll
        for (int kb = 0; kb < 4; ++kb) S[kt] = mfma16(*(const LAS bf16x8*)(L + kbase[kb] + kt * 4096), qf[kb], S[kt]); }
    const float sc = 0.08838834764831845f * 1.4426950408889634f, sl2 = slope * 1.4426950408889634f;
    float mx = -INFINITY;
#pragma unroll
    for (int kt = 0; kt < 10; ++kt)
#pragma unroll
        for (int jj = 0; jj < 4; ++jj) { const int kj = 16 * w + 16 * kt + 4 * kg + jj, delta = 128 + qi - kj;
            const bool ok = delta >= 0 && delta <= 128 && (blk > 0 || kj >= 128);
            const float v = ok ? S[kt][jj] * sc - sl2 * (float)delta : -INFINITY; S[kt][jj] = v; mx = fmaxf(mx, v); }
    mx = fmaxf(mx, __shfl_xor(mx, 16)); mx = fmaxf(mx, __shfl_xor(mx, 32));
    float sum = 0.f;
#pragma unroll
    for (int kt = 0; kt < 10; ++kt)
#pragma unroll
        for (int jj = 0; jj < 4; ++jj) { const float p = exp2f(S[kt][jj] - mx); S[kt][jj] = p; sum += p; }
    sum += __shfl_xor(sum, 16); sum += __shfl_xor(sum, 32);
    bf16x8 pb[5];
#pragma unroll
    for (int kb2 = 0; kb2 < 5; ++kb2) pb[kb2] = pack8(S[2 * kb2], S[2 * kb2 + 1]);
    f32x4 O[8];
    const int rq = m16 >> 2, cq = m16 & 3;
    unsigned vbase[8];
#pragma unroll
    for (int dt = 0; dt < 8; ++dt) vbase[dt] = (unsigned)(AT_V + at_off(16 * w + 4 * kg + rq, 2 * dt + (cq >> 1)) + 8 * (cq & 1));
#pragma unroll
    for (int dt = 0; dt < 8; ++dt) { O[dt] = (f32x4){0.f, 0.f, 0.f, 0.f}; bf16x4 lo[5], hi[5]; tr_read10(vbase[dt], lo, hi);
#pragma unroll
        for (int kb2 = 0; kb2 < 5; ++kb2) { bf16x8 vf; vf[0] = lo[kb2][0]; vf[1] = lo[kb2][1]; vf[2] = lo[kb2][2]; vf[3] = lo[kb2][3]; vf[4] = hi[kb2][0]; vf[5] = hi[kb2][1]; vf[6] = hi[kb2][2]; vf[7] = hi[kb2][3];
            O[dt] = mfma16(vf, pb[kb2], O[dt]); } }
    const float inv = 1.0f / sum;
#pragma unroll
    for (int dt = 0; dt < 8; ++dt) { v2u o; o.x = pk2(O[dt][0] * inv, O[dt][1] * inv); o.y = pk2(O[dt][2] * inv, O[dt][3] * inv);
        *(GAS v2u*)(OG + qrow * 1536 + hh * 128 + 16 * dt + 4 * kg) = o; }
    if (kg == 0) LSE[qrow * 12 + hh] = (mx + log2f(sum)) * 0.6931471805599453f;
    WG_BARRIER();
}

__device__ __forceinline__ float half_sum(float v) { v = row_sum16(v); v += __shfl_xor(v, 16); return v; }
__device__ __forceinline__ void attn_sample_unit(Frame& F, int unit) {
#ifdef NO_SATTN
    return;
#endif
    const int lane = F.lane, w = F.wave;
    const bf16* U = (const bf16*)(F.ws + WS_U); bf16* OG = (bf16*)(F.ws + WS_OG); float* LSE = (float*)(F.ws + WS_LSE);
    const int b = unit & 127, g = unit >> 7;
    const int s = w & 3, h = 2 * (w >> 2) + (lane >> 5), dl = lane & 31, hh = g * 4 + h;
    const int dil = g == 0 ? 1 : (g == 1 ? 4 : 16), wb = g == 0 ? 128 : (g == 1 ? 512 : 2048);
    const float* cache = F.in[g == 0 ? IN_C128 : (g == 1 ? IN_C512 : IN_C2048)] + (size_t)b * wb * 1024 + h * 128 + 4 * dl;
    const float L2E = 1.4426950408889634f;
    const float sl2 = exp2f(-8.0f * (float)(hh + 1) / 12.0f) * (float)dil * L2E;
    const size_t qrow = (size_t)(MP + 4 * b + s);
    f32x4 q; { const v2u qq = *(const GAS v2u*)(U + qrow * NINP + U_QA + hh * 128 + 4 * dl); const float sc = 0.08838834764831845f * L2E;
        q = (f32x4){bflo(qq.x) * sc, bfhi(qq.x) * sc, bflo(qq.y) * sc, bfhi(qq.y) * sc}; }
    float m = -INFINITY, l = 0.f; f32x4 o = {0.f, 0.f, 0.f, 0.f};
    const int jn = (g == 0) ? s : 0;
    for (int j = 0; j <= jn; ++j) { const size_t kr = (size_t)(MP + 4 * b + s - dil * j) * NINP + hh * 128 + 4 * dl;
        const v2u kk = *(const GAS v2u*)(U + kr + U_KA), vv = *(const GAS v2u*)(U + kr + U_VA);
        const float sc = half_sum(bflo(kk.x) * q[0] + bfhi(kk.x) * q[1] + bflo(kk.y) * q[2] + bfhi(kk.y) * q[3]) - sl2 * (float)j;
        const float mn = fmaxf(m, sc), al = exp2f(m - mn), p = exp2f(sc - mn); m = mn; l = l * al + p;
        o = o * al + (f32x4){bflo(vv.x), bfhi(vv.x), bflo(vv.y), bfhi(vv.y)} * p; }
    f32x4 kA[8], vA[8], kB[8], vB[8];
#define SA_LOAD(KF, VF, BLK) do { _Pragma("unroll") for (int i = 0; i < 8; ++i) { const int j = jn + 1 + 8 * (BLK) + i; int idx = wb + s - dil * j; idx = idx < 0 ? 0 : idx; \
        KF[i] = *(const GAS f32x4*)(cache + (size_t)idx * 1024); VF[i] = *(const GAS f32x4*)(cache + (size_t)idx * 1024 + 512); } } while (0)
#define SA_COMP(KF, VF, BLK) do { float sc[8]; float mb = -INFINITY; \
        _Pragma("unroll") for (int i = 0; i < 8; ++i) { const int j = jn + 1 + 8 * (BLK) + i; \
            float d = half_sum(KF[i][0] * q[0] + KF[i][1] * q[1] + KF[i][2] * q[2] + KF[i][3] * q[3]) - sl2 * (float)j; \
            d = (j <= 128) ? d : -INFINITY; sc[i] = d; mb = fmaxf(mb, d); } \
        const float mn = fmaxf(m, mb), al = exp2f(m - mn); m = mn; l *= al; o = o * al; \
        _Pragma("unroll") for (int i = 0; i < 8; ++i) { const float p = exp2f(sc[i] - mn); l += p; o = o + VF[i] * p; } } while (0)
    SA_LOAD(kA, vA, 0);
    for (int blk = 0; blk < 16; blk += 2) {
        SA_LOAD(kB, vB, blk + 1);
        SA_COMP(kA, vA, blk);
        if (blk + 2 < 16) SA_LOAD(kA, vA, blk + 2);
        SA_COMP(kB, vB, blk + 1);
    }
#undef SA_LOAD
#undef SA_COMP
    const float inv = 1.0f / l;
    v2u ov; ov.x = pk2(o[0] * inv, o[1] * inv); ov.y = pk2(o[2] * inv, o[3] * inv);
    *(GAS v2u*)(OG + qrow * 1536 + hh * 128 + 4 * dl) = ov;
    if (dl == 0) LSE[qrow * 12 + hh] = (m + log2f(l)) * 0.6931471805599453f;
}

__device__ __forceinline__ void attn_merge(Frame& F) {
    const bf16* OG = (const bf16*)(F.ws + WS_OG); const float* LSE = (const float*)(F.ws + WS_LSE); bf16* OA = (bf16*)(F.ws + WS_OA);
    const long gt = (long)F.bx * 512 + F.tid, NT = (long)F.G * 512;
    for (long c = gt; c < (long)MT * 64; c += NT) {
        const int row = (int)(c >> 6), hs = (int)(c >> 4) & 3, e8 = (int)c & 15;
        const float l0 = LSE[(size_t)row * 12 + hs], l1 = LSE[(size_t)row * 12 + 4 + hs], l2 = LSE[(size_t)row * 12 + 8 + hs];
        const float m = fmaxf(l0, fmaxf(l1, l2)); float w0 = __expf(l0 - m), w1 = __expf(l1 - m), w2 = __expf(l2 - m); const float inv = 1.0f / (w0 + w1 + w2); w0 *= inv; w1 *= inv; w2 *= inv;
        const v4u a = *(const GAS v4u*)(OG + (size_t)row * 1536 + hs * 128 + e8 * 8), bq = *(const GAS v4u*)(OG + (size_t)row * 1536 + (4 + hs) * 128 + e8 * 8), cq = *(const GAS v4u*)(OG + (size_t)row * 1536 + (8 + hs) * 128 + e8 * 8);
        v4u o;
        o.x = pk2(w0 * bflo(a.x) + w1 * bflo(bq.x) + w2 * bflo(cq.x), w0 * bfhi(a.x) + w1 * bfhi(bq.x) + w2 * bfhi(cq.x));
        o.y = pk2(w0 * bflo(a.y) + w1 * bflo(bq.y) + w2 * bflo(cq.y), w0 * bfhi(a.y) + w1 * bfhi(bq.y) + w2 * bfhi(cq.y));
        o.z = pk2(w0 * bflo(a.z) + w1 * bflo(bq.z) + w2 * bflo(cq.z), w0 * bfhi(a.z) + w1 * bfhi(bq.z) + w2 * bfhi(cq.z));
        o.w = pk2(w0 * bflo(a.w) + w1 * bflo(bq.w) + w2 * bflo(cq.w), w0 * bfhi(a.w) + w1 * bfhi(bq.w) + w2 * bfhi(cq.w));
        *(GAS v4u*)(OA + (size_t)row * 512 + hs * 128 + e8 * 8) = o;
    }
}

#ifndef MK_N_LAUNCHES
#define MK_N_LAUNCHES 1
#endif
constexpr int N_PHASES = 12;
struct Args { const float* in[23]; float* out; unsigned char* ws; int ph_lo, ph_hi, sub, qi; };
static_assert(sizeof(Args) == 23 * 8 + 8 + 8 + 16, "Args has no padding");

__device__ __forceinline__ int q_next(Frame& F, int qi) {
    if (F.tid == 0) F.MISC[16] = __hip_atomic_fetch_add((unsigned*)(F.ctl + CW_Q + 64 * qi), 1u, __ATOMIC_RELAXED, __HIP_MEMORY_SCOPE_AGENT);
    __syncthreads();
    const int v = (int)F.MISC[16];
    __syncthreads();
    return v;
}

#ifndef PH5_MASK
#define PH5_MASK 7
#endif
__device__ __forceinline__ void phase5(Frame& F, int qi, int sub) {
    if ((sub & 1) && F.bx < NB * 8) gdn_scan_chain(F, F.bx);
    if (F.bx >= 32 && F.bx < 96) for (;;) { const int u = q_next(F, 3 * qi); if (u >= 128) break; if (sub & 2) attn_sample_unit(F, 256 + u); }
    for (;;) { const int u = q_next(F, 3 * qi + 1); if (u >= 256) break; if (sub & 2) attn_sample_unit(F, (u < 128) ? 128 + u : u - 128); }
    for (;;) { const int u = q_next(F, 3 * qi + 2); if (u >= 1536) break; if (sub & 4) attn_prompt_unit(F, u); }
}
__global__ void __launch_bounds__(NWAVES * 64, 2) mk_fwd(Args args) {
    extern __shared__ __attribute__((aligned(16))) unsigned char lds[];
    Frame F;
    F.lds = (LAS unsigned char*)lds;
    { unsigned z = 0u; asm volatile("" : "+v"(z)); F.ldv = (LAS unsigned char*)lds + z; }
    F.MISC = (volatile LAS unsigned*)(F.lds + MISC_OFF);
    F.tid = threadIdx.x; F.lane = F.tid & 63; F.wave = __builtin_amdgcn_readfirstlane(F.tid >> 6);
    F.G = gridDim.x; F.bx = blockIdx.x;
    F.ws = args.ws; F.out = args.out; F.ctl = (gu32*)(args.ws + WS_CTL);
    F.in = args.in;
    for (int u = F.tid; u < (LDS_BYTES - LDSCTL_OFF) / 4; u += NWAVES * 64) ((LAS unsigned*)(F.lds + LDSCTL_OFF))[u] = 0u;
    __syncthreads();
    const bool one = (args.ph_hi - args.ph_lo) > 1;
    XcdBarrier bar; bar.bar = (unsigned*)(F.ctl + CW_BAR); bar.x = 0; bar.st = nullptr;
    if (one) bar = xcd_barrier_post((unsigned*)(F.ctl + CW_BAR), F.MISC + 8);
    const int lo = args.ph_lo, hi = args.ph_hi;
#ifndef PHASE_MASK
#define PHASE_MASK 0xFFF
#endif
#define IN(k) ((((PHASE_MASK) >> (k)) & 1) && lo <= (k) && (k) < hi)
#define SEAM(k) do { if (IN(k) && IN((k) + 1)) xcd_barrier(bar); } while (0)

    bf16* XB = (bf16*)(F.ws + WS_XB); bf16* ACT = (bf16*)(F.ws + WS_ACT); float* X1 = (float*)(F.ws + WS_X1); bf16* X1B = (bf16*)(F.ws + WS_X1B);
    bf16* UU = (bf16*)(F.ws + WS_U); float* BA = (float*)(F.ws + WS_BA); bf16* OB = (bf16*)(F.ws + WS_OB); bf16* OA = (bf16*)(F.ws + WS_OA);
    bf16* M1 = (bf16*)(F.ws + WS_M1); bf16* MG = (bf16*)(F.ws + WS_MG); float* X2 = (float*)(F.ws + WS_X2); bf16* X2B = (bf16*)(F.ws + WS_X2B);
    float* SSQ2 = (float*)(args.ws + WS_CTL) + CW_SSQ2; float* SSQ3 = (float*)(args.ws + WS_CTL) + CW_SSQ3; float* SSQ4 = (float*)(args.ws + WS_CTL) + CW_SSQ4;

#ifndef DUP_MASK
#define DUP_MASK 0
#endif
#define DUP(k) (((DUP_MASK) >> (k)) & 1)
    if (IN(0)) { p0_prologue(F); } SEAM(0);
    if (IN(1)) {
        pg8::Gemm g{XB, (const bf16*)(F.ws + WS_W1A), MT, NGU, D}; pg8::StaticOrder S; S.init(MT, NGU, F.G, F.bx);
        pg8::EpiSwiglu E{ACT, (const float*)(F.ws + WS_RSTD1), 0};
        pg8::gemm_phase<pg8::EpiSwiglu, pg8::StaticOrder, true, true>(F.lds + RING_OFF, g, S, E);
    } SEAM(1);
    if (IN(2)) {
        pg8::Gemm g{ACT, (const bf16*)(F.ws + WS_W1B), MP, D, FF}; pg8::StaticOrder S; S.init(MP, D, F.G, F.bx);
        pg8::EpiResidB<0> E{F.in[IN_XP], F.in[IN_XS] - (size_t)MP * D, nullptr, X1B, nullptr, SSQ2, 0.5f};
        pg8::gemm_phase<pg8::EpiResidB<0>, pg8::StaticOrder, true, true>(F.lds + RING_OFF, g, S, E);
        if (args.sub & 8) skinny_resid<FF, 0>(F, ACT, (const bf16*)(F.ws + WS_W1B), F.in[IN_XS] - (size_t)MP * D, nullptr, X1B, nullptr, SSQ2, 0.5f);
    } SEAM(2);
    if (IN(3)) {
        pg8::Gemm g{X1B, (const bf16*)(F.ws + WS_WIN), MT, U_BA, D}; pg8::StaticOrder S; S.init(MT, U_BA, F.G, F.bx);
        pg8::EpiU E{UU, BA, SSQ2};
        pg8::gemm_phase<pg8::EpiU, pg8::StaticOrder, true, true>(F.lds + RING_OFF, g, S, E);
        skinny_ba(F, X1B, (const bf16*)(F.ws + WS_WIN), SSQ2, BA);
    } SEAM(3);
    if (IN(4)) {
        if (args.sub & 1) { PrepIn pin; int i = F.bx;
            if (i < NREC) prep_fetch(F, (i & 31) >> 3, i & 7, i >> 5, pin);
            for (; i < NREC; i += F.G) { const int nx = i + F.G; gdn_prep_unit(F, (i & 31) >> 3, i & 7, i >> 5, pin, nx < NREC, (nx & 31) >> 3, nx & 7, nx >> 5); } }
        if (args.sub & 2) for (int j = F.bx; j < DB * 8; j += F.G) gdn_sample_unit(F, j >> 3, j & 7);
        if (args.sub & 4) copy_outputs(F);
    } SEAM(4);
    if (IN(5)) {
        phase5(F, args.qi, args.sub);
    } SEAM(5);
    if (IN(6)) { attn_merge(F); } SEAM(6);
    if (IN(7)) {
        { pg8::Gemm g{OA, (const bf16*)(F.ws + WS_WPA), MP, D, 512}; pg8::StaticOrder S; S.init(MP, D, F.G, F.bx);
          pg8::EpiGate<0> E{UU, nullptr, M1};
          pg8::gemm_phase<pg8::EpiGate<0>, pg8::StaticOrder, true, true>(F.lds + RING_OFF, g, S, E); }
        { pg8::Gemm g{OB, (const bf16*)(F.ws + WS_WPB), MP, D, D}; pg8::StaticOrder S; S.init(MP, D, F.G, F.bx);
          pg8::EpiGate<1> E{UU, M1, MG};
          pg8::gemm_phase<pg8::EpiGate<1>, pg8::StaticOrder, true, true>(F.lds + RING_OFF, g, S, E); }
        if (args.sub & 8) skinny_merge(F, OA, (const bf16*)(F.ws + WS_WPA), OB, (const bf16*)(F.ws + WS_WPB), UU, MG);
    } SEAM(7);
    if (IN(8)) {
        pg8::Gemm g{MG, (const bf16*)(F.ws + WS_WOUT), MP, D, D}; pg8::StaticOrder S; S.init(MP, D, F.G, F.bx);
        pg8::EpiResidB<1> E{nullptr, nullptr, X1B, X2B, nullptr, SSQ3, 1.0f};
        pg8::gemm_phase<pg8::EpiResidB<1>, pg8::StaticOrder, true, true>(F.lds + RING_OFF, g, S, E);
        skinny_resid<D, 1>(F, MG, (const bf16*)(F.ws + WS_WOUT), nullptr, X1B, X2B, nullptr, SSQ3, 1.0f);
    } SEAM(8);
    if (IN(9)) {
        pg8::Gemm g{X2B, (const bf16*)(F.ws + WS_W2A), MT, NGU, D}; pg8::StaticOrder S; S.init(MT, NGU, F.G, F.bx);
        pg8::EpiSwiglu E{ACT, SSQ3, 1};
        pg8::gemm_phase<pg8::EpiSwiglu, pg8::StaticOrder, true, true>(F.lds + RING_OFF, g, S, E);
    } SEAM(9);
    if (IN(10)) {
        pg8::Gemm g{ACT, (const bf16*)(F.ws + WS_W2B), MP, D, FF}; pg8::StaticOrder S; S.init(MP, D, F.G, F.bx);
        pg8::EpiResidB<2> E{nullptr, nullptr, X2B, nullptr, F.out + O_Y, SSQ4, 0.5f};
        pg8::gemm_phase<pg8::EpiResidB<2>, pg8::StaticOrder, true, true>(F.lds + RING_OFF, g, S, E);
        skinny_resid<FF, 2>(F, ACT, (const bf16*)(F.ws + WS_W2B), nullptr, X2B, nullptr, F.out + O_Y, SSQ4, 0.5f);
    } SEAM(10);
    if (IN(11)) { final_norm(F); }
#undef IN
#undef SEAM
}

extern "C" void kernel_launch(void* const* d_in, const int* in_sizes, int n_in, void* d_out, int out_size, void* d_ws, size_t ws_size, hipStream_t stream) {
    static int grid = 0;
    if (grid == 0) {
        if (n_in != 23 || out_size != (int)O_END || ws_size < WS_END) { fprintf(stderr, "kernel_launch: unexpected sizes n_in %d out %d ws %zu (need %zu)\n", n_in, out_size, ws_size, (size_t)WS_END); grid = -1; return; }
        int dev = 0, cus = 0, per_cu = 0;
        if (hipGetDevice(&dev) != hipSuccess || hipDeviceGetAttribute(&cus, hipDeviceAttributeMultiprocessorCount, dev) != hipSuccess) { grid = -1; return; }
        if (hipFuncSetAttribute((const void*)mk_fwd, hipFuncAttributeMaxDynamicSharedMemorySize, LDS_BYTES) != hipSuccess) { fprintf(stderr, "kernel_launch: hipFuncSetAttribute failed\n"); grid = -1; return; }
        if (hipOccupancyMaxActiveBlocksPerMultiprocessor(&per_cu, (const void*)mk_fwd, NWAVES * 64, LDS_BYTES) != hipSuccess || per_cu < 1) { fprintf(stderr, "kernel_launch: occupancy query says %d\n", per_cu); per_cu = 1; }
        (void)hipGetLastError();
        grid = cus;
    }
    if (grid < 0) return;
    if (hipMemsetAsync((char*)d_ws + WS_CTL, 0, CTL_ZERO_BYTES, stream) != hipSuccess) return;
    Args a{};
    for (int i = 0; i < 23; ++i) a.in[i] = (const float*)d_in[i];
    a.out = (float*)d_out; a.ws = (unsigned char*)d_ws;
#if MK_N_LAUNCHES == 1
    a.ph_lo = 0; a.ph_hi = N_PHASES; a.sub = 15; a.qi = 0;
    hipLaunchKernelGGL(mk_fwd, dim3(grid), dim3(NWAVES * 64), LDS_BYTES, stream, a);
#ifdef EXTRA_MASK
    for (int p = 0; p < N_PHASES; ++p) if ((EXTRA_MASK >> p) & 1) { a.ph_lo = p; a.ph_hi = p + 1; a.sub = EXTRA_SUB; a.qi = 1; hipLaunchKernelGGL(mk_fwd, dim3(grid), dim3(NWAVES * 64), LDS_BYTES, stream, a); }
#endif
#else
    a.sub = 15; a.qi = 0;
    for (int p = 0; p < N_PHASES; ++p) { a.ph_lo = p; a.ph_hi = p + 1; hipLaunchKernelGGL(mk_fwd, dim3(grid), dim3(NWAVES * 64), LDS_BYTES, stream, a); }
#endif
}
```

Baseline: 1.591 ms.

## Pipeline prompt attention K/V prefetch and move GDN sample and copies into dynamic queues

The prompt attention unit becomes a persistent loop that takes units from an atomic queue and prefetches the next unit's K and V tiles into LDS while the current unit computes. It also drops the always-masked tenth key tile and uses the hardware exp2 and rcp instructions. The GDN sample units and the output copies leave phase 4 and become queue-driven work items in phase 5, with copies split into fixed chunks, to balance load across blocks. Ablation bits (sub>>8) are added for experiments; with the defaults they are zero, so every path stays enabled. The queue count per qi goes from 3 to 5 slots, which assumes the control area has room for them.

```diff
diff --git a/kernel.hip b/kernel.hip
--- a/kernel.hip
+++ b/kernel.hip
@@ -454,6 +454,14 @@
     int tid, lane, wave, G, bx;
     const float* const* in; float* out; unsigned char* ws;
 };
+__device__ __forceinline__ int q_next(Frame& F, int qi) {
+    if (F.tid == 0) F.MISC[16] = __hip_atomic_fetch_add((unsigned*)(F.ctl + CW_Q + 64 * qi), 1u, __ATOMIC_RELAXED, __HIP_MEMORY_SCOPE_AGENT);
+    __syncthreads();
+    const int v = (int)F.MISC[16];
+    __syncthreads();
+    return v;
+}
+
 #define IN_XP 0
 #define IN_XS 1
 #define IN_C128 2
@@ -667,7 +675,7 @@
     }
     if (F.wave == 0) { in.bl = BA[(size_t)(row_base + F.lane) * 16 + h]; in.al = BA[(size_t)(row_base + F.lane) * 16 + 8 + h]; }
 }
-__device__ __forceinline__ void gdn_prep_unit(Frame& F, int b, int h, int n, PrepIn& in, bool has_next, int nb_, int nh_, int nn_) {
+__device__ __forceinline__ void gdn_prep_unit(Frame& F, int b, int h, int n, PrepIn& in, bool has_next, int nb_, int nh_, int nn_, int abl) {
     LAS unsigned char* L = F.ldv;
     LAS float* TAB = (LAS float*)(L + GP_TAB);
     LAS float* GKK = (LAS float*)(L + GP_GKK);
@@ -690,7 +698,7 @@
         if (lane == 0) ((float*)(F.ws + WS_GE))[uidx] = __expf(gl);
     }
     WG_BARRIER();
-    if (tid < 384) {
+    if (tid < 384 && !(abl & 1)) {
         const int tensor = cv_tensor, c0 = cv_c0, t0 = cv_t0;
         f32x4 x[19];
 #pragma unroll
@@ -721,7 +729,7 @@
     if (has_next) prep_fetch(F, nb_, nh_, nn_, in);
     {
         const int m16 = lane & 15, kg = lane >> 4;
-        for (int job = wave; job < 24; job += 8) {
+        if (!(abl & 2)) for (int job = wave; job < 24; job += 8) {
             int kind, it, jt;
             if (job < 20) { kind = job >= 10; int j = job % 10; it = 0; while (j > it) { j -= it + 1; ++it; } jt = j; }
             else { kind = 2; it = jt = job - 20; }
@@ -747,7 +755,7 @@
         TAB[256 + t] = rk; TAB[320 + t] = rq; TAB[384 + t] = rq * TAB[128 + t]; TAB[448 + t] = rk * TAB[192 + t]; TAB[512 + t] = rk * TAB[t] * TAB[128 + t];
     }
     WG_BARRIER();
-    {
+    if (!(abl & 4)) {
         for (int e = tid; e < 4096; e += 512) { const int i = e >> 6, j = e & 63;
             if (j < i) GKK[i * GKP + j] = TAB[i] * TAB[256 + i] * TAB[256 + j] * GKK[i * GKP + j] * __expf(TAB[64 + i] - TAB[64 + j]); }
         const int m16 = lane & 15, kg = lane >> 4;
@@ -781,7 +789,7 @@
     }
     WG_BARRIER();
     LAS float* TIF = GQK;
-    {
+    if (!(abl & 8)) {
         const int m16 = lane & 15, kg = lane >> 4;
         if (wave == 0) {
             const LAS float* Ab = GKK + (16 * kg) * GKP + 16 * kg; float r[16];
@@ -824,7 +832,7 @@
           *(LAS v4u*)(L + GP_TI + row * 144 + 16 * cg) = o; }
     }
     WG_BARRIER();
-    {
+    if (!(abl & 16)) {
         const int m16 = lane & 15, kg = lane >> 4;
 #pragma unroll
         for (int it = 0; it < 4; ++it) {
@@ -1077,14 +1085,14 @@
     }
     src = (size_t)srow * NINP + scol;
 }
-__device__ __forceinline__ void copy_outputs(Frame& F) {
+constexpr int COPY_TOT = 65536 + 262144 + 1048576 + 3 * 65536 + 4608 + 147456, COPY_ITEMS = 512, COPY_PER = (COPY_TOT + COPY_ITEMS - 1) / COPY_ITEMS;
+__device__ __forceinline__ void copy_item(Frame& F, int item) {
     const bf16* U = (const bf16*)(F.ws + WS_U);
-    const int gt = F.bx * 512 + F.tid, NT = F.G * 512;
-    constexpr int TOT = 65536 + 262144 + 1048576 + 3 * 65536 + 4608 + 147456;
-    for (int c0 = gt; c0 < TOT; c0 += 4 * NT) {
+    const int lo = item * COPY_PER, hi = (lo + COPY_PER < COPY_TOT) ? lo + COPY_PER : COPY_TOT;
+    for (int c0 = lo + F.tid; c0 < hi; c0 += 4 * 512) {
         v4u v[4]; float* dst[4];
 #pragma unroll
-        for (int k = 0; k < 4; ++k) { const int c = c0 + k * NT; dst[k] = nullptr; v[k] = (v4u){0u, 0u, 0u, 0u}; if (c < TOT) { size_t so; copy_map(F, c, so, dst[k]); v[k] = *(const GAS v4u*)(U + so); } }
+        for (int k = 0; k < 4; ++k) { const int c = c0 + k * 512; dst[k] = nullptr; v[k] = (v4u){0u, 0u, 0u, 0u}; if (c < hi) { size_t so; copy_map(F, c, so, dst[k]); v[k] = *(const GAS v4u*)(U + so); } }
 #pragma unroll
         for (int k = 0; k < 4; ++k) if (dst[k]) { *(GAS f32x4*)dst[k] = (f32x4){bflo(v[k].x), bfhi(v[k].x), bflo(v[k].y), bfhi(v[k].y)}; *(GAS f32x4*)(dst[k] + 4) = (f32x4){bflo(v[k].z), bfhi(v[k].z), bflo(v[k].w), bfhi(v[k].w)}; }
     }
@@ -1098,71 +1106,102 @@
                  "ds_read_b64_tr_b16 %8, %10 offset:32768\n\tds_read_b64_tr_b16 %9, %10 offset:36864\n\ts_waitcnt lgkmcnt(0)"
                  : "=&v"(lo[0]), "=&v"(hi[0]), "=&v"(lo[1]), "=&v"(hi[1]), "=&v"(lo[2]), "=&v"(hi[2]), "=&v"(lo[3]), "=&v"(hi[3]), "=&v"(lo[4]), "=&v"(hi[4]) : "v"(a) : "memory"); }
 
-__device__ __forceinline__ void attn_prompt_unit(Frame& F, int unit) {
+struct AtDec { int h, b, g, dil, r, blk, hh; };
+__device__ __forceinline__ AtDec at_decode(int unit) {
+    AtDec d; d.h = unit & 3; const int rb = (unit >> 2) & 31; d.b = (unit >> 7) & 3; d.g = unit >> 9;
+    d.dil = d.g == 0 ? 1 : (d.g == 1 ? 4 : 16); const int nb = 32 / d.dil; d.r = rb / nb; d.blk = rb % nb; d.hh = d.g * 4 + d.h; return d;
+}
+template <int WHICH>
+__device__ __forceinline__ void at_issue(Frame& F, const AtDec& d) {
+    LAS unsigned char* L = F.ldv; LAS unsigned char* Ls = F.lds;
+    const int tid = F.tid, w = F.wave;
+    constexpr int REG = WHICH ? AT_V : AT_K;
+    const int t4 = tid >> 4, ch = (tid & 15) ^ (((t4 & 3) << 2) | ((t4 >> 2) & 3));
+    const unsigned voff = (unsigned)(t4 * d.dil * NINP + ch * 8) * 2u;
+    const char* ub = (const char*)(F.ws + WS_U) + ((size_t)(d.b * SEQ + (d.blk * 128 - 128) * d.dil + d.r) * NINP + (WHICH ? U_VA : U_KA) + d.hh * 128) * 2;
+    const size_t slab = (size_t)32 * d.dil * NINP * 2;
+#pragma unroll 1
+    for (int it = 0; it < 8; ++it) {
+        if (d.blk > 0 || it >= 4) __builtin_amdgcn_global_load_lds((const unsigned*)(ub + it * slab + voff), (LAS unsigned*)(Ls + REG + (it * 512 + w * 64) * 16), 16, 0, 0);
+        else *(LAS v4u*)(L + REG + (tid + 512 * it) * 16) = (v4u){0u, 0u, 0u, 0u}; }
+    if (tid < 256) *(LAS v4u*)(L + REG + (4096 + tid) * 16) = (v4u){0u, 0u, 0u, 0u};
+}
+__device__ __forceinline__ void attn_prompt_loop(Frame& F, int qh, int nunits, bool enabled, int abl) {
 #ifdef NO_PATTN
     return;
 #endif
     LAS unsigned char* L = F.ldv;
-    const int tid = F.tid, lane = F.lane, w = F.wave, m16 = lane & 15, kg = lane >> 4;
+    const int lane = F.lane, w = F.wave, m16 = lane & 15, kg = lane >> 4;
     const bf16* U = (const bf16*)(F.ws + WS_U); bf16* OG = (bf16*)(F.ws + WS_OG); float* LSE = (float*)(F.ws + WS_LSE);
-    const int h = unit & 3, rb = (unit >> 2) & 31, b = (unit >> 7) & 3, g = unit >> 9;
-    const int dil = g == 0 ? 1 : (g == 1 ? 4 : 16), nb = 32 / dil, r = rb / nb, blk = rb % nb, hh = g * 4 + h;
-    const float slope = exp2f(-8.0f * (float)(hh + 1) / 12.0f) * (float)dil;
-    { LAS unsigned char* Ls = F.lds;
-#pragma unroll 1
-      for (int it = 0; it < 8; ++it) { const int i = tid + 512 * it, row = i >> 4, chp = i & 15, ch = chp ^ (((row & 3) << 2) | ((row >> 2) & 3));
-          if (blk > 0 || it >= 4) { const size_t gr = (size_t)(b * SEQ + (blk * 128 + row - 128) * dil + r) * NINP;
-              __builtin_amdgcn_global_load_lds((const unsigned*)(U + gr + U_KA + hh * 128 + ch * 8), (LAS unsigned*)(Ls + AT_K + (it * 512 + w * 64) * 16), 16, 0, 0);
-              __builtin_amdgcn_global_load_lds((const unsigned*)(U + gr + U_VA + hh * 128 + ch * 8), (LAS unsigned*)(Ls + AT_V + (it * 512 + w * 64) * 16), 16, 0, 0);
-          } else { *(LAS v4u*)(L + AT_K + i * 16) = (v4u){0u, 0u, 0u, 0u}; *(LAS v4u*)(L + AT_V + i * 16) = (v4u){0u, 0u, 0u, 0u}; } }
-      if (tid < 256) { *(LAS v4u*)(L + AT_K + (4096 + tid) * 16) = (v4u){0u, 0u, 0u, 0u}; *(LAS v4u*)(L + AT_V + (4096 + tid) * 16) = (v4u){0u, 0u, 0u, 0u}; } }
-    const int qi = 16 * w + m16; const size_t qrow = (size_t)(b * SEQ + (blk * 128 + qi) * dil + r);
-    bf16x8 qf[4];
-#pragma unroll
-    for (int kb = 0; kb < 4; ++kb) qf[kb] = *(const GAS bf16x8*)(U + qrow * NINP + U_QA + hh * 128 + 32 * kb + 8 * kg);
-    asm volatile("s_waitcnt vmcnt(0)" ::: "memory");
-    WG_BARRIER();
-    f32x4 S[10];
-    int kbase[4];
-#pragma unroll
-    for (int kb = 0; kb < 4; ++kb) kbase[kb] = AT_K + at_off(16 * w + m16, 4 * kb + kg);
-#pragma unroll
-    for (int kt = 0; kt < 10; ++kt) { S[kt] = (f32x4){0.f, 0.f, 0.f, 0.f};
-#pragma unroll
-        for (int kb = 0; kb < 4; ++kb) S[kt] = mfma16(*(const LAS bf16x8*)(L + kbase[kb] + kt * 4096), qf[kb], S[kt]); }
-    const float sc = 0.08838834764831845f * 1.4426950408889634f, sl2 = slope * 1.4426950408889634f;
-    float mx = -INFINITY;
-#pragma unroll
-    for (int kt = 0; kt < 10; ++kt)
-#pragma unroll
-        for (int jj = 0; jj < 4; ++jj) { const int kj = 16 * w + 16 * kt + 4 * kg + jj, delta = 128 + qi - kj;
-            const bool ok = delta >= 0 && delta <= 128 && (blk > 0 || kj >= 128);
-            const float v = ok ? S[kt][jj] * sc - sl2 * (float)delta : -INFINITY; S[kt][jj] = v; mx = fmaxf(mx, v); }
-    mx = fmaxf(mx, __shfl_xor(mx, 16)); mx = fmaxf(mx, __shfl_xor(mx, 32));
-    float sum = 0.f;
-#pragma unroll
-    for (int kt = 0; kt < 10; ++kt)
-#pragma unroll
-        for (int jj = 0; jj < 4; ++jj) { const float p = exp2f(S[kt][jj] - mx); S[kt][jj] = p; sum += p; }
-    sum += __shfl_xor(sum, 16); sum += __shfl_xor(sum, 32);
-    bf16x8 pb[5];
-#pragma unroll
-    for (int kb2 = 0; kb2 < 5; ++kb2) pb[kb2] = pack8(S[2 * kb2], S[2 * kb2 + 1]);
-    f32x4 O[8];
-    const int rq = m16 >> 2, cq = m16 & 3;
-    unsigned vbase[8];
-#pragma unroll
-    for (int dt = 0; dt < 8; ++dt) vbase[dt] = (unsigned)(AT_V + at_off(16 * w + 4 * kg + rq, 2 * dt + (cq >> 1)) + 8 * (cq & 1));
-#pragma unroll
-    for (int dt = 0; dt < 8; ++dt) { O[dt] = (f32x4){0.f, 0.f, 0.f, 0.f}; bf16x4 lo[5], hi[5]; tr_read10(vbase[dt], lo, hi);
-#pragma unroll
-        for (int kb2 = 0; kb2 < 5; ++kb2) { bf16x8 vf; vf[0] = lo[kb2][0]; vf[1] = lo[kb2][1]; vf[2] = lo[kb2][2]; vf[3] = lo[kb2][3]; vf[4] = hi[kb2][0]; vf[5] = hi[kb2][1]; vf[6] = hi[kb2][2]; vf[7] = hi[kb2][3];
-            O[dt] = mfma16(vf, pb[kb2], O[dt]); } }
-    const float inv = 1.0f / sum;
-#pragma unroll
-    for (int dt = 0; dt < 8; ++dt) { v2u o; o.x = pk2(O[dt][0] * inv, O[dt][1] * inv); o.y = pk2(O[dt][2] * inv, O[dt][3] * inv);
-        *(GAS v2u*)(OG + qrow * 1536 + hh * 128 + 16 * dt + 4 * kg) = o; }
-    if (kg == 0) LSE[qrow * 12 + hh] = (mx + log2f(sum)) * 0.6931471805599453f;
+    int unit = (abl & 16) ? F.bx : q_next(F, qh);
+    if (unit >= nunits || !enabled) { while (unit < nunits) unit = q_next(F, qh); return; }
+    AtDec d = at_decode(unit);
+    if (!(abl & 1)) { at_issue<0>(F, d); at_issue<1>(F, d); }
+    for (;;) {
+        const int nunit = (abl & 16) ? unit + F.G : q_next(F, qh); const bool more = nunit < nunits;
+        AtDec dn = at_decode(more ? nunit : 0);
+        const float slope = exp2f(-8.0f * (float)(d.hh + 1) / 12.0f) * (float)d.dil;
+        const int qi = 16 * w + m16; const size_t qrow = (size_t)(d.b * SEQ + (d.blk * 128 + qi) * d.dil + d.r);
+        bf16x8 qf[4];
+#pragma unroll
+        for (int kb = 0; kb < 4; ++kb) qf[kb] = *(const GAS bf16x8*)(U + qrow * NINP + U_QA + d.hh * 128 + 32 * kb + 8 * kg);
+        asm volatile("s_waitcnt vmcnt(0)" ::: "memory");
+        WG_BARRIER();
+        f32x4 S[10];
+        int kbase[4];
+#pragma unroll
+        for (int kb = 0; kb < 4; ++kb) kbase[kb] = AT_K + at_off(16 * w + m16, 4 * kb + kg);
+#pragma unroll
+        for (int kt = 0; kt < 9; ++kt) { S[kt] = (f32x4){0.f, 0.f, 0.f, 0.f};
+            if (!(abl & 2)) {
+#pragma unroll
+            for (int kb = 0; kb < 4; ++kb) S[kt] = mfma16(*(const LAS bf16x8*)(L + kbase[kb] + kt * 4096), qf[kb], S[kt]); } }
+        S[9] = (f32x4){0.f, 0.f, 0.f, 0.f};
+        WG_BARRIER();
+        if (more && !(abl & 1)) at_issue<0>(F, dn);
+        const float sc = 0.08838834764831845f * 1.4426950408889634f, sl2 = slope * 1.4426950408889634f;
+        float bj[4];
+#pragma unroll
+        for (int jj = 0; jj < 4; ++jj) bj[jj] = -sl2 * (float)(128 + m16 - 4 * kg - jj);
+        float mx = -INFINITY;
+#pragma unroll
+        for (int kt = 0; kt < 9; ++kt) { const bool tile_ok = d.blk > 0 || (w + kt >= 8); const float tb = sl2 * (float)(16 * kt);
+#pragma unroll
+            for (int jj = 0; jj < 4; ++jj) { float v = S[kt][jj] * sc + (bj[jj] + tb);
+                if (kt == 0) v = (m16 <= 4 * kg + jj) ? v : -INFINITY;
+                if (kt == 8) v = (m16 >= 4 * kg + jj) ? v : -INFINITY;
+                v = tile_ok ? v : -INFINITY; S[kt][jj] = v; mx = fmaxf(mx, v); } }
+        mx = fmaxf(mx, __shfl_xor(mx, 16)); mx = fmaxf(mx, __shfl_xor(mx, 32));
+        float sum = 0.f;
+#pragma unroll
+        for (int kt = 0; kt < 9; ++kt)
+#pragma unroll
+            for (int jj = 0; jj < 4; ++jj) { const float p = __builtin_amdgcn_exp2f(S[kt][jj] - mx); S[kt][jj] = p; sum += p; }
+        sum += __shfl_xor(sum, 16); sum += __shfl_xor(sum, 32);
+        bf16x8 pb[5];
+#pragma unroll
+        for (int kb2 = 0; kb2 < 5; ++kb2) pb[kb2] = pack8(S[2 * kb2], S[2 * kb2 + 1]);
+        f32x4 O[8];
+        const int rq = m16 >> 2, cq = m16 & 3;
+        unsigned vbase[8];
+#pragma unroll
+        for (int dt = 0; dt < 8; ++dt) vbase[dt] = (unsigned)(AT_V + at_off(16 * w + 4 * kg + rq, 2 * dt + (cq >> 1)) + 8 * (cq & 1));
+#pragma unroll
+        for (int dt = 0; dt < 8; ++dt) { O[dt] = (f32x4){0.f, 0.f, 0.f, 0.f}; if (abl & 4) continue; bf16x4 lo[5], hi[5]; tr_read10(vbase[dt], lo, hi);
+#pragma unroll
+            for (int kb2 = 0; kb2 < 5; ++kb2) { bf16x8 vf; vf[0] = lo[kb2][0]; vf[1] = lo[kb2][1]; vf[2] = lo[kb2][2]; vf[3] = lo[kb2][3]; vf[4] = hi[kb2][0]; vf[5] = hi[kb2][1]; vf[6] = hi[kb2][2]; vf[7] = hi[kb2][3];
+                O[dt] = mfma16(vf, pb[kb2], O[dt]); } }
+        WG_BARRIER();
+        if (more && !(abl & 1)) at_issue<1>(F, dn);
+        const float inv = __builtin_amdgcn_rcpf(sum);
+        if (!(abl & 8))
+#pragma unroll
+        for (int dt = 0; dt < 8; ++dt) { v2u o; o.x = pk2(O[dt][0] * inv, O[dt][1] * inv); o.y = pk2(O[dt][2] * inv, O[dt][3] * inv);
+            *(GAS v2u*)(OG + qrow * 1536 + d.hh * 128 + 16 * dt + 4 * kg) = o; }
+        if (kg == 0) LSE[qrow * 12 + d.hh] = (mx + log2f(sum)) * 0.6931471805599453f;
+        if (!more) break;
+        d = dn; unit = nunit;
+    }
     WG_BARRIER();
 }
 
@@ -1237,22 +1276,16 @@
 struct Args { const float* in[23]; float* out; unsigned char* ws; int ph_lo, ph_hi, sub, qi; };
 static_assert(sizeof(Args) == 23 * 8 + 8 + 8 + 16, "Args has no padding");
 
-__device__ __forceinline__ int q_next(Frame& F, int qi) {
-    if (F.tid == 0) F.MISC[16] = __hip_atomic_fetch_add((unsigned*)(F.ctl + CW_Q + 64 * qi), 1u, __ATOMIC_RELAXED, __HIP_MEMORY_SCOPE_AGENT);
-    __syncthreads();
-    const int v = (int)F.MISC[16];
-    __syncthreads();
-    return v;
-}
-
 #ifndef PH5_MASK
 #define PH5_MASK 7
 #endif
 __device__ __forceinline__ void phase5(Frame& F, int qi, int sub) {
     if ((sub & 1) && F.bx < NB * 8) gdn_scan_chain(F, F.bx);
-    if (F.bx >= 32 && F.bx < 96) for (;;) { const int u = q_next(F, 3 * qi); if (u >= 128) break; if (sub & 2) attn_sample_unit(F, 256 + u); }
-    for (;;) { const int u = q_next(F, 3 * qi + 1); if (u >= 256) break; if (sub & 2) attn_sample_unit(F, (u < 128) ? 128 + u : u - 128); }
-    for (;;) { const int u = q_next(F, 3 * qi + 2); if (u >= 1536) break; if (sub & 4) attn_prompt_unit(F, u); }
+    if (F.bx >= 32 && F.bx < 96) for (;;) { const int u = q_next(F, 5 * qi); if (u >= 128) break; if (sub & 16) attn_sample_unit(F, 256 + u); }
+    for (;;) { const int u = q_next(F, 5 * qi + 1); if (u >= DB * 8) break; if (sub & 32) gdn_sample_unit(F, u >> 3, u & 7); }
+    for (;;) { const int u = q_next(F, 5 * qi + 2); if (u >= 256) break; if (sub & 2) attn_sample_unit(F, (u < 128) ? 128 + u : u - 128); }
+    for (;;) { const int u = q_next(F, 5 * qi + 3); if (u >= COPY_ITEMS) break; if (sub & 64) copy_item(F, u); }
+    attn_prompt_loop(F, 5 * qi + 4, 1536, (sub & 4) != 0, sub >> 8);
 }
 __global__ void __launch_bounds__(NWAVES * 64, 2) mk_fwd(Args args) {
     extern __shared__ __attribute__((aligned(16))) unsigned char lds[];
@@ -1306,9 +1339,7 @@
     if (IN(4)) {
         if (args.sub & 1) { PrepIn pin; int i = F.bx;
             if (i < NREC) prep_fetch(F, (i & 31) >> 3, i & 7, i >> 5, pin);
-            for (; i < NREC; i += F.G) { const int nx = i + F.G; gdn_prep_unit(F, (i & 31) >> 3, i & 7, i >> 5, pin, nx < NREC, (nx & 31) >> 3, nx & 7, nx >> 5); } }
-        if (args.sub & 2) for (int j = F.bx; j < DB * 8; j += F.G) gdn_sample_unit(F, j >> 3, j & 7);
-        if (args.sub & 4) copy_outputs(F);
+            for (; i < NREC; i += F.G) { const int nx = i + F.G; gdn_prep_unit(F, (i & 31) >> 3, i & 7, i >> 5, pin, nx < NREC, (nx & 31) >> 3, nx & 7, nx >> 5, args.sub >> 8); } }
     } SEAM(4);
     if (IN(5)) {
         phase5(F, args.qi, args.sub);
@@ -1362,13 +1393,13 @@
     for (int i = 0; i < 23; ++i) a.in[i] = (const float*)d_in[i];
     a.out = (float*)d_out; a.ws = (unsigned char*)d_ws;
 #if MK_N_LAUNCHES == 1
-    a.ph_lo = 0; a.ph_hi = N_PHASES; a.sub = 15; a.qi = 0;
+    a.ph_lo = 0; a.ph_hi = N_PHASES; a.sub = 127; a.qi = 0;
     hipLaunchKernelGGL(mk_fwd, dim3(grid), dim3(NWAVES * 64), LDS_BYTES, stream, a);
 #ifdef EXTRA_MASK
     for (int p = 0; p < N_PHASES; ++p) if ((EXTRA_MASK >> p) & 1) { a.ph_lo = p; a.ph_hi = p + 1; a.sub = EXTRA_SUB; a.qi = 1; hipLaunchKernelGGL(mk_fwd, dim3(grid), dim3(NWAVES * 64), LDS_BYTES, stream, a); }
 #endif
 #else
-    a.sub = 15; a.qi = 0;
+    a.sub = 127; a.qi = 0;
     for (int p = 0; p < N_PHASES; ++p) { a.ph_lo = p; a.ph_hi = p + 1; hipLaunchKernelGGL(mk_fwd, dim3(grid), dim3(NWAVES * 64), LDS_BYTES, stream, a); }
 #endif
 }
```

Measured after the change: 1.560 ms. 1.02x faster.
